# Performance work log

Hardware: AMD Instinct MI355X
Metric: run time of the kernel (lower is better)

The kernel has to match this reference:

```python
"""Hybrid decoder trunk: DEPTH layers, each with a parallel-branch token-mixing sub-layer and a squared-ReLU MLP, both sandwich RMS-normalised.

Token-mixing sub-layer (all branches read the same pre-normed input h):
  one combined input projection h @ w_in whose columns are partitioned into
    [RG-LRU x-branch | RG-LRU gelu gate branch | NSA queries | NSA K/V (compressed, selected, window) |
     NSA branch gates | memory-attention queries | 3 per-channel merge gates]
  A) Griffin recurrent branch: causal depthwise conv (width 4) -> RG-LRU (associative scan) * gelu(gate)
  B) native sparse attention: compressed-block, gathered top-k selected-block and banded sliding-window
     attention (rotary, GQA), combined by per-head sigmoid gates
  C) cross-attention (4 heads) into 256 memory tokens
  each branch -> its own projection to D_MODEL, merged by sigmoid(per-channel gate) weighted sum,
  then one output projection, post-RMSNorm, residual add.
Inputs: x (BATCH, SEQ, D_MODEL) f32, mem (BATCH, 256, D_MODEL) f32, positions (BATCH, SEQ) int32,
        per-layer parameters stacked along a leading DEPTH axis.
Output: (BATCH, SEQ, D_MODEL).
"""
import jax, jax.numpy as jnp
from jax import lax
import numpy as np

D_MODEL = 1024
BATCH = 2
SEQ = 8192
DEPTH = 4

MEM_LEN = 256
D_RNN = D_MODEL
LRU_BLOCKS = 8
LRU_BW = D_RNN // LRU_BLOCKS
CONV_W = 4
LRU_C = 8.0
N_HEADS = 16
HEAD_DIM = 64
N_KV = 4
GROUP = N_HEADS // N_KV
NSA_W = N_HEADS * HEAD_DIM
KV_W = N_KV * HEAD_DIM
CMP_STRIDE = 16
CMP_LEN = 2 * CMP_STRIDE
CMP_HIDDEN = 4 * HEAD_DIM
SEL_LEN = 64
N_SELECT = 16
WINDOW = 512
Q_BLOCK = 128
MEM_HEADS = 4
MEM_HEAD_DIM = D_MODEL // MEM_HEADS
MEM_W = MEM_HEADS * MEM_HEAD_DIM
D_FF = 4 * D_MODEL
ROPE_THETA = 10000.0
EPS = 1e-6
NEG = -1e30
FORCE = 1e4

IN_SPLITS = (D_RNN, D_RNN, NSA_W, 6 * KV_W, 3 * N_HEADS, MEM_W, 3 * D_MODEL)
D_IN = sum(IN_SPLITS)
IN_OFFSETS = tuple(int(v) for v in np.cumsum(IN_SPLITS)[:-1])


def rmsnorm(x, g):
    xf = x.astype(jnp.float32)
    y = xf * lax.rsqrt(jnp.mean(xf * xf, axis=-1, keepdims=True) + EPS)
    return (y * g.astype(jnp.float32)).astype(x.dtype)


def rope(x, pos):
    hd = x.shape[-1]
    half = hd // 2
    inv = ROPE_THETA ** (-jnp.arange(half, dtype=jnp.float32) * 2.0 / hd)
    ang = pos.astype(jnp.float32)[..., None] * inv
    cos = jnp.cos(ang)[:, :, None, :]
    sin = jnp.sin(ang)[:, :, None, :]
    xf = x.astype(jnp.float32)
    x1, x2 = xf[..., :half], xf[..., half:]
    return jnp.concatenate([x1 * cos - x2 * sin, x2 * cos + x1 * sin], axis=-1).astype(x.dtype)


def masked_softmax(sc, mask):
    sc = jnp.where(mask, sc.astype(jnp.float32), NEG)
    m = jnp.max(sc, axis=-1, keepdims=True)
    p = jnp.where(mask, jnp.exp(sc - m), 0.0)
    return p / jnp.maximum(jnp.sum(p, axis=-1, keepdims=True), 1e-30)


def block_diag_linear(x, w, b):
    B_, S_, C = x.shape
    xb = x.reshape(B_, S_, LRU_BLOCKS, LRU_BW)
    return (jnp.einsum('bsnc,ncd->bsnd', xb, w) + b).reshape(B_, S_, C)


def rglru_branch(xr, yr, conv_w, conv_b, wr, br, wi, bi, lam):
    xc = lax.conv_general_dilated(
        xr, conv_w[:, None, :], window_strides=(1,), padding=[(CONV_W - 1, 0)],
        dimension_numbers=('NWC', 'WIO', 'NWC'), feature_group_count=D_RNN) + conv_b
    r = jax.nn.sigmoid(block_diag_linear(xc, wr, br))
    i = jax.nn.sigmoid(block_diag_linear(xc, wi, bi))
    log_a = -LRU_C * jax.nn.softplus(-lam.astype(jnp.float32)) * r.astype(jnp.float32)
    a = jnp.exp(log_a)
    b = jnp.sqrt(-jnp.expm1(2.0 * log_a)) * (i * xc).astype(jnp.float32)

    def combine(left, right):
        a1, b1 = left
        a2, b2 = right
        return a1 * a2, a2 * b1 + b2

    _, h = lax.associative_scan(combine, (a, b), axis=1)
    return h.astype(xr.dtype) * jax.nn.gelu(yr)


def nsa_branch(q, kv, gates, positions, cmp_pe, cmp_w1, cmp_b1, cmp_w2):
    B_, S_, _ = q.shape
    n_cmp = S_ // CMP_STRIDE - 1
    n_sel = S_ // SEL_LEN
    top_n = min(N_SELECT, n_sel)
    n_qblk = S_ // Q_BLOCK
    scale = HEAD_DIM ** -0.5

    q = rope(q.reshape(B_, S_, N_HEADS, HEAD_DIM), positions)
    q = q.reshape(B_, S_, N_KV, GROUP, HEAD_DIM).transpose(0, 2, 3, 1, 4)
    kv = kv.reshape(B_, S_, 6, N_KV, HEAD_DIM)
    k_c, v_c, k_s, v_s, k_w, v_w = [kv[:, :, j] for j in range(6)]

    def compress(t, j):
        chunks = t.reshape(B_, S_ // CMP_STRIDE, CMP_STRIDE, N_KV, HEAD_DIM)
        blocks = jnp.concatenate([chunks[:, :-1], chunks[:, 1:]], axis=2)
        blocks = blocks + cmp_pe[j][None, None, :, None, :]
        flat = blocks.transpose(0, 1, 3, 2, 4).reshape(B_, n_cmp, N_KV, CMP_LEN * HEAD_DIM)
        hid = jax.nn.gelu(flat @ cmp_w1[j] + cmp_b1[j])
        return hid @ cmp_w2[j]

    cmp_end = jnp.arange(n_cmp) * CMP_STRIDE + CMP_LEN - 1
    k_cmp = rope(compress(k_c, 0), positions[:, cmp_end]).transpose(0, 2, 1, 3)
    v_cmp = compress(v_c, 1).transpose(0, 2, 1, 3)

    k_sel = rope(k_s, positions).transpose(0, 2, 1, 3).reshape(B_, N_KV, n_sel, SEL_LEN, HEAD_DIM)
    v_sel = v_s.transpose(0, 2, 1, 3).reshape(B_, N_KV, n_sel, SEL_LEN, HEAD_DIM)
    c0 = jnp.arange(n_cmp)[:, None] * CMP_STRIDE
    s0 = jnp.arange(n_sel)[None, :] * SEL_LEN
    overlap = jnp.clip(jnp.minimum(c0 + CMP_LEN, s0 + SEL_LEN) - jnp.maximum(c0, s0), 0, None).astype(jnp.float32) / CMP_LEN

    pad = ((0, 0), (0, 0), (WINDOW, 0), (0, 0))
    k_win = jnp.pad(rope(k_w, positions).transpose(0, 2, 1, 3), pad)
    v_win = jnp.pad(v_w.transpose(0, 2, 1, 3), pad)

    g = jax.nn.sigmoid(gates.astype(jnp.float32)).reshape(B_, S_, N_KV, GROUP, 3).transpose(0, 2, 3, 1, 4)
    bi = jnp.arange(B_)[:, None, None, None]
    gi = jnp.arange(N_KV)[None, :, None, None]
    blk = jnp.arange(n_sel)

    def one_block(i):
        s = i * Q_BLOCK
        t = s + jnp.arange(Q_BLOCK)
        qb = lax.dynamic_slice_in_dim(q, s, Q_BLOCK, axis=3)
        gb = lax.dynamic_slice_in_dim(g, s, Q_BLOCK, axis=3)
        sc = jnp.einsum('bgrqd,bgcd->bgrqc', qb, k_cmp) * scale
        p_c = masked_softmax(sc, cmp_end[None, :] <= t[:, None])
        o_c = jnp.einsum('bgrqc,bgcd->bgrqd', p_c.astype(v_cmp.dtype), v_cmp)
        imp = jnp.einsum('bgrqc,cj->bgqj', p_c, overlap)
        forced = (blk[None, :] == 0) | (blk[None, :] == (t // SEL_LEN)[:, None])
        causal_blk = blk[None, :] * SEL_LEN <= t[:, None]
        imp = jnp.where(forced, FORCE, jnp.where(causal_blk, imp, -FORCE))
        _, idx = lax.top_k(imp, top_n)
        k_g = k_sel[bi, gi, idx].reshape(B_, N_KV, Q_BLOCK, top_n * SEL_LEN, HEAD_DIM)
        v_g = v_sel[bi, gi, idx].reshape(B_, N_KV, Q_BLOCK, top_n * SEL_LEN, HEAD_DIM)
        kpos = (idx[..., None] * SEL_LEN + jnp.arange(SEL_LEN)).reshape(B_, N_KV, Q_BLOCK, top_n * SEL_LEN)
        sc = jnp.einsum('bgrqd,bgqkd->bgrqk', qb, k_g) * scale
        p_s = masked_softmax(sc, (kpos <= t[:, None])[:, :, None])
        o_s = jnp.einsum('bgrqk,bgqkd->bgrqd', p_s.astype(v_g.dtype), v_g)
        k_wb = lax.dynamic_slice_in_dim(k_win, s, Q_BLOCK + WINDOW, axis=2)
        v_wb = lax.dynamic_slice_in_dim(v_win, s, Q_BLOCK + WINDOW, axis=2)
        wpos = s - WINDOW + jnp.arange(Q_BLOCK + WINDOW)
        wmask = (wpos[None, :] <= t[:, None]) & (wpos[None, :] > t[:, None] - WINDOW) & (wpos[None, :] >= 0)
        sc = jnp.einsum('bgrqd,bgkd->bgrqk', qb, k_wb) * scale
        p_w = masked_softmax(sc, wmask)
        o_w = jnp.einsum('bgrqk,bgkd->bgrqd', p_w.astype(v_wb.dtype), v_wb)
        o = gb[..., 0:1] * o_c + gb[..., 1:2] * o_s + gb[..., 2:3] * o_w
        return o.astype(q.dtype)

    out = lax.map(one_block, jnp.arange(n_qblk))
    return out.transpose(1, 0, 4, 2, 3, 5).reshape(B_, S_, NSA_W)


def memory_branch(qm, mem, ln_g, w_kv):
    B_, S_, _ = qm.shape
    M_ = mem.shape[1]
    kv = (rmsnorm(mem, ln_g) @ w_kv).reshape(B_, M_, 2, MEM_HEADS, MEM_HEAD_DIM)
    k, v = kv[:, :, 0], kv[:, :, 1]
    q = qm.reshape(B_, S_, MEM_HEADS, MEM_HEAD_DIM)
    sc = jnp.einsum('bshd,bmhd->bhsm', q, k) * (MEM_HEAD_DIM ** -0.5)
    p = jax.nn.softmax(sc.astype(jnp.float32), axis=-1)
    o = jnp.einsum('bhsm,bmhd->bshd', p.astype(v.dtype), v)
    return o.reshape(B_, S_, MEM_W)


def setup_inputs(seed: int = 0) -> dict:
    key = jax.random.key(seed)
    ks = iter(jax.random.split(key, 40))
    f32 = jnp.float32

    def nrm(shape, fan_in):
        return jax.random.normal(next(ks), shape, f32) * (fan_in ** -0.5)

    def gain(shape):
        return 1.0 + 0.05 * jax.random.normal(next(ks), shape, f32)

    def small(shape, s=0.02):
        return s * jax.random.normal(next(ks), shape, f32)

    x = jax.random.normal(next(ks), (BATCH, SEQ, D_MODEL), f32)
    mem = jax.random.normal(next(ks), (BATCH, MEM_LEN, D_MODEL), f32)
    positions = jnp.broadcast_to(jnp.arange(SEQ, dtype=jnp.int32)[None, :], (BATCH, SEQ))
    u = jax.random.uniform(next(ks), (DEPTH, D_RNN), f32, minval=0.9, maxval=0.999)
    sa = u ** (1.0 / LRU_C)
    lru_lambda = jnp.log(sa) - jnp.log1p(-sa)
    return {
        "x": x,
        "mem": mem,
        "positions": positions,
        "ln_mix_pre": gain((DEPTH, D_MODEL)),
        "w_in": nrm((DEPTH, D_MODEL, D_IN), D_MODEL),
        "conv_w": nrm((DEPTH, CONV_W, D_RNN), CONV_W),
        "conv_b": small((DEPTH, D_RNN)),
        "lru_wr": nrm((DEPTH, LRU_BLOCKS, LRU_BW, LRU_BW), LRU_BW),
        "lru_br": small((DEPTH, LRU_BLOCKS, LRU_BW)),
        "lru_wi": nrm((DEPTH, LRU_BLOCKS, LRU_BW, LRU_BW), LRU_BW),
        "lru_bi": small((DEPTH, LRU_BLOCKS, LRU_BW)),
        "lru_lambda": lru_lambda,
        "cmp_pe": small((DEPTH, 2, CMP_LEN, HEAD_DIM), 0.1),
        "cmp_w1": nrm((DEPTH, 2, CMP_LEN * HEAD_DIM, CMP_HIDDEN), CMP_LEN * HEAD_DIM),
        "cmp_b1": small((DEPTH, 2, CMP_HIDDEN)),
        "cmp_w2": nrm((DEPTH, 2, CMP_HIDDEN, HEAD_DIM), CMP_HIDDEN),
        "ln_mem": gain((DEPTH, D_MODEL)),
        "w_mem_kv": nrm((DEPTH, D_MODEL, 2 * MEM_W), D_MODEL),
        "w_br_rnn": nrm((DEPTH, D_RNN, D_MODEL), D_RNN),
        "w_br_nsa": nrm((DEPTH, NSA_W, D_MODEL), NSA_W),
        "w_br_mem": nrm((DEPTH, MEM_W, D_MODEL), MEM_W),
        "w_out": nrm((DEPTH, D_MODEL, D_MODEL), D_MODEL),
        "ln_mix_post": gain((DEPTH, D_MODEL)),
        "ln_mlp_pre": gain((DEPTH, D_MODEL)),
        "mlp_w1": nrm((DEPTH, D_MODEL, D_FF), D_MODEL),
        "mlp_w2": nrm((DEPTH, D_FF, D_MODEL), D_FF),
        "ln_mlp_post": gain((DEPTH, D_MODEL)),
    }


def reference(x, mem, positions, ln_mix_pre, w_in, conv_w, conv_b, lru_wr, lru_br, lru_wi, lru_bi,
              lru_lambda, cmp_pe, cmp_w1, cmp_b1, cmp_w2, ln_mem, w_mem_kv, w_br_rnn, w_br_nsa,
              w_br_mem, w_out, ln_mix_post, ln_mlp_pre, mlp_w1, mlp_w2, ln_mlp_post):
    for l in range(DEPTH):
        h = rmsnorm(x, ln_mix_pre[l])
        proj = h @ w_in[l]
        xr, yr, q, kv, g_nsa, qm, g_merge = jnp.split(proj, IN_OFFSETS, axis=-1)
        o_a = rglru_branch(xr, yr, conv_w[l], conv_b[l], lru_wr[l], lru_br[l],
                           lru_wi[l], lru_bi[l], lru_lambda[l])
        o_b = nsa_branch(q, kv, g_nsa, positions, cmp_pe[l], cmp_w1[l], cmp_b1[l], cmp_w2[l])
        o_c = memory_branch(qm, mem, ln_mem[l], w_mem_kv[l])
        ga, gb, gc = jnp.split(jax.nn.sigmoid(g_merge), 3, axis=-1)
        merged = ga * (o_a @ w_br_rnn[l]) + gb * (o_b @ w_br_nsa[l]) + gc * (o_c @ w_br_mem[l])
        x = x + rmsnorm(merged @ w_out[l], ln_mix_post[l])
        h = rmsnorm(x, ln_mlp_pre[l])
        x = x + rmsnorm(jnp.square(jax.nn.relu(h @ mlp_w1[l])) @ mlp_w2[l], ln_mlp_post[l])
    return x
```

## Files before the change

kernel.hip:

```cpp
#include <hip/hip_runtime.h>
#include <hip/hip_cooperative_groups.h>
#include <cstdint>
#include <cstdio>
namespace cg = cooperative_groups;

#define LAS __attribute__((address_space(3)))
#define DI __device__ __forceinline__
typedef unsigned short bf16_t;
typedef short bf16x8 __attribute__((ext_vector_type(8)));
typedef short s16x4 __attribute__((ext_vector_type(4)));
typedef float f32x4 __attribute__((ext_vector_type(4)));
typedef float f32x16 __attribute__((ext_vector_type(16)));
typedef float f32x2 __attribute__((ext_vector_type(2)));
typedef unsigned u32x4 __attribute__((ext_vector_type(4)));
typedef unsigned u32x2 __attribute__((ext_vector_type(2)));
typedef __bf16 bf16x2v __attribute__((ext_vector_type(2)));
typedef unsigned long long u64;

constexpr int T_ = 16384, S_ = 8192, D_ = 1024, FF_ = 4096, LDP = 8960, NLAYER = 4;
constexpr int C_XR = 0, C_YR = 1024, C_Q = 2048, C_KC = 3072, C_VC = 3328, C_KS = 3584, C_VS = 3840, C_KW = 4096, C_VW = 4352,
              C_QM = 4608, C_GM = 5632, C_GN = 8704;
constexpr float EPS = 1e-6f;
constexpr float LOG2E = 1.4426950408889634f;

constexpr size_t al256(size_t x) { return (x + 255) & ~(size_t)255; }
constexpr size_t WS_PROJ = 0;
constexpr size_t WS_WIN = al256(WS_PROJ + (size_t)(T_ + 64) * LDP * 2);
constexpr size_t WS_WMKV = WS_WIN + (size_t)LDP * 1024 * 2;
constexpr size_t WS_WBRA = WS_WMKV + (size_t)2048 * 1024 * 2;
constexpr size_t WS_WBRB = WS_WBRA + (size_t)1024 * 1024 * 2;
constexpr size_t WS_WBRC = WS_WBRB + (size_t)1024 * 1024 * 2;
constexpr size_t WS_WOUT = WS_WBRC + (size_t)1024 * 1024 * 2;
constexpr size_t WS_WM1 = WS_WOUT + (size_t)1024 * 1024 * 2;
constexpr size_t WS_WM2 = WS_WM1 + (size_t)4096 * 1024 * 2;
constexpr size_t WS_WC1 = WS_WM2 + (size_t)4096 * 1024 * 2;
constexpr size_t WS_WC2 = WS_WC1 + (size_t)2 * 256 * 2048 * 2;
constexpr size_t WS_WLRU = WS_WC2 + (size_t)2 * 256 * 256 * 2;
constexpr size_t WS_H = WS_WLRU + (size_t)2048 * 128 * 2;
constexpr size_t WS_VTS = WS_H + (size_t)T_ * 1024 * 2;
constexpr size_t WS_VTW = WS_VTS + (size_t)8 * 64 * S_ * 2;
constexpr size_t WS_XC = WS_VTW + (size_t)8 * 64 * S_ * 2;
constexpr size_t WS_RI = WS_XC + (size_t)T_ * 1024 * 2;
constexpr size_t WS_HID = WS_RI + (size_t)T_ * 2048 * 2;
constexpr size_t WS_CRAW = WS_HID + (size_t)8192 * 256 * 2;
constexpr size_t WS_KCMP = WS_CRAW + (size_t)8192 * 64 * 4;
constexpr size_t WS_VTCMP = WS_KCMP + (size_t)8 * 512 * 64 * 2;
constexpr size_t WS_MEMN = WS_VTCMP + (size_t)8 * 512 * 64 * 2;
constexpr size_t WS_KMEM = WS_MEMN + (size_t)512 * 1024 * 2;
constexpr size_t WS_VTMEM = WS_KMEM + (size_t)512 * 1024 * 2;
constexpr size_t WS_SCA = WS_VTMEM + (size_t)512 * 1024 * 2;
constexpr size_t WS_SCH = WS_SCA + (size_t)2 * 128 * 1024 * 4;
constexpr size_t WS_CBP = WS_SCH + (size_t)2 * 128 * 1024 * 4;
constexpr size_t WS_CBIAS = WS_CBP + (size_t)16 * 512 * 4;
constexpr size_t WS_KF = al256(WS_CBIAS + 512 * 4);
constexpr size_t WS_BAR = WS_KF + (size_t)8 * 64 * S_ * 2;
constexpr size_t WS_END = WS_BAR + 16384;
constexpr int L_BARST = 147392;

#ifndef GREP
#define GREP 1
#endif
constexpr int LDS_BYTES = 147456;

DI unsigned f2bf(float f) { unsigned u = __builtin_bit_cast(unsigned, f); return (u + 0x7fffu + ((u >> 16) & 1u)) >> 16; }
DI unsigned pk2(float lo, float hi) { f32x2 f = {lo, hi}; bf16x2v r = __builtin_convertvector(f, bf16x2v); return __builtin_bit_cast(unsigned, r); }
DI float bf2f(unsigned short b) { return __builtin_bit_cast(float, (unsigned)b << 16); }
DI float bflo(unsigned w) { return __builtin_bit_cast(float, w << 16); }
DI float bfhi(unsigned w) { return __builtin_bit_cast(float, w & 0xffff0000u); }
DI float fexp2(float x) { return __builtin_amdgcn_exp2f(x); }
DI float sigmoidf_(float x) { return 1.0f / (1.0f + fexp2(-x * LOG2E)); }
DI float gelu_tanh(float x) { const float z = 0.7978845608028654f * (x + 0.044715f * x * x * x); return x / (1.0f + fexp2(-2.0f * LOG2E * z)); }
DI float shx(float v, int mask, int lane) { return __builtin_bit_cast(float, __builtin_amdgcn_ds_bpermute((lane ^ mask) << 2, __builtin_bit_cast(int, v))); }
DI u64 shx64(u64 v, int mask, int lane) { const int a = (lane ^ mask) << 2; const unsigned lo = (unsigned)__builtin_amdgcn_ds_bpermute(a, (int)(unsigned)v), hi = (unsigned)__builtin_amdgcn_ds_bpermute(a, (int)(unsigned)(v >> 32)); return ((u64)hi << 32) | lo; }
DI unsigned pk4_fp8(float a, float b, float c, float d) { int w = 0; w = __builtin_amdgcn_cvt_pk_fp8_f32(a, b, w, false); w = __builtin_amdgcn_cvt_pk_fp8_f32(c, d, w, true); return (unsigned)w; }
DI long mk64(unsigned lo, unsigned hi) { return (long)(((u64)hi << 32) | (u64)lo); }
DI int opaque_s(int v) { asm volatile("" : "+s"(v)); return v; }
DI float wave_sum(float v, int lane) {
#pragma unroll
    for (int o = 1; o < 64; o <<= 1) v += shx(v, o, lane);
    return v;
}

namespace pg8 {
constexpr int BM = 256, BK = 64, HALF = 128, HTB = HALF * BK * 2, STAGE_BYTES = 8 * HTB, NXCD = 8, WGM = 8;
__host__ __device__ __forceinline__ int lds_byte(int r, int c) { const int st = (r >> 4) * 2 + (c >> 5), rr = r & 15, cc = c & 31, ob = rr * 64 + cc * 2; return st * 1024 + (ob ^ (((ob >> 9) & 1) << 5)); }
__host__ __device__ __forceinline__ void stage_rc(int b, int& R, int& C) { const int st = b / 1024, sb = b % 1024, swz = sb ^ (((sb >> 9) & 1) << 5); R = (st >> 1) * 16 + swz / 64; C = (st & 1) * 32 + (swz % 64) / 2; }
__host__ __device__ __forceinline__ int perm32(int rho) { const int n = rho >> 4, i = rho & 15; return 8 * (i >> 2) + 4 * n + (i & 3); }

struct Unit { int pm, pn; unsigned aoff, boff; };
struct Gemm { const bf16_t* A; const bf16_t* Bt; int lda, ldb, K, kstepA, kstepB; };

struct Sched {
    int nM, nN, G, c, kind, mdiv; unsigned a0, sAm, sAn, b0, sBn, sBb;
    DI bool next(int i, Unit& u) const {
        const long L = (long)i * G + c; const int nwg = nM * nN; if (L >= nwg) return false;
        int wgid = (int)L; { const int q = nwg / NXCD, r = nwg % NXCD, xcd = wgid % NXCD, off = wgid / NXCD; wgid = (xcd < r ? xcd * (q + 1) : r * (q + 1) + (xcd - r) * q) + off; }
        const int nig = WGM * nN, gid = wgid / nig, fm = gid * WGM, gsz = (nM - fm) < WGM ? (nM - fm) : WGM;
        const int pm = fm + ((wgid % nig) % gsz), pn = (wgid % nig) / gsz;
        u.pm = pm; u.pn = pn;
        if (kind == 1) {
            const int j = pm >> 4, b = (pm >> 3) & 1, g = (pm >> 1) & 3, ch = pm & 1;
            u.aoff = (unsigned)(((b * S_ + ch * 4096) * LDP + C_KC + j * 256 + g * 64) * 2); u.boff = (unsigned)(j * 256 * 2048 * 2);
        } else { const unsigned bb = (unsigned)(pm / mdiv); u.aoff = a0 + (unsigned)pm * sAm + (unsigned)pn * sAn; u.boff = b0 + (unsigned)pn * sBn + bb * sBb; }
        return true;
    }
};

DI unsigned cvt_pk_bf16(float lo, float hi) { return pk2(lo, hi); }

struct EpiBf16 {
    static constexpr bool PERM = true;
    bf16_t* O; int ldc; int act; float scale; const float* bias; int oc0;
    DI void operator()(const f32x4 (&acc)[2][2][4][2], const Unit& u, int wr, int wc, int fr, int fq) const {
        const int row0 = u.pm * 256 + wr * 64 + fr, col0 = oc0 + u.pn * 256 + wc * 32 + 8 * fq, bc0 = (u.pm >> 4) * 256 + wc * 32 + 8 * fq;
#pragma unroll
        for (int ai = 0; ai < 2; ++ai)
#pragma unroll
            for (int m = 0; m < 4; ++m) { bf16_t* rowp = O + (size_t)(row0 + ai * HALF + m * 16) * ldc + col0;
#pragma unroll
                for (int bj = 0; bj < 2; ++bj) { f32x4 v0 = acc[ai][bj][m][0], v1 = acc[ai][bj][m][1];
                    if (act == 0) { v0 = v0 * scale; v1 = v1 * scale; }
                    else if (act == 1) {
#pragma unroll
                        for (int e = 0; e < 4; ++e) { const float a = fmaxf(v0[e], 0.f), b = fmaxf(v1[e], 0.f); v0[e] = a * a; v1[e] = b * b; } }
                    else { const f32x4 b0 = *(const f32x4*)(bias + bc0 + bj * HALF), b1 = *(const f32x4*)(bias + bc0 + bj * HALF + 4);
#pragma unroll
                        for (int e = 0; e < 4; ++e) { v0[e] = gelu_tanh(v0[e] + b0[e]); v1[e] = gelu_tanh(v1[e] + b1[e]); } }
                    u32x4 w; w.x = cvt_pk_bf16(v0[0], v0[1]); w.y = cvt_pk_bf16(v0[2], v0[3]); w.z = cvt_pk_bf16(v1[0], v1[1]); w.w = cvt_pk_bf16(v1[2], v1[3]);
                    *(u32x4*)(rowp + bj * HALF) = w; } }
    }
};
struct EpiF32 {
    static constexpr bool PERM = false;
    float* O; int ldc; int ncol;
    DI void operator()(const f32x4 (&acc)[2][2][4][2], const Unit& u, int wr, int wc, int fr, int fq) const {
        const int row0 = u.pm * 256 + wr * 64 + fr, col0 = u.pn * 256 + wc * 32 + 4 * fq;
#pragma unroll
        for (int ai = 0; ai < 2; ++ai)
#pragma unroll
            for (int m = 0; m < 4; ++m) { float* rowp = O + (size_t)(row0 + ai * HALF + m * 16) * ldc;
#pragma unroll
                for (int bj = 0; bj < 2; ++bj)
#pragma unroll
                    for (int n = 0; n < 2; ++n) { const int c = col0 + bj * HALF + n * 16; if (c < ncol) *(f32x4*)(rowp + c) = acc[ai][bj][m][n]; } }
    }
};
struct EpiMerge {
    static constexpr bool PERM = false;
    const bf16_t* gate; int ldg; float* M; bf16_t* Hout; int mode;
    DI void operator()(const f32x4 (&acc)[2][2][4][2], const Unit& u, int wr, int wc, int fr, int fq) const {
        const int row0 = u.pm * 256 + wr * 64 + fr, col0 = u.pn * 256 + wc * 32 + 4 * fq;
#pragma unroll
        for (int ai = 0; ai < 2; ++ai)
#pragma unroll
            for (int m = 0; m < 4; ++m) { const size_t r = (size_t)(row0 + ai * HALF + m * 16);
#pragma unroll
                for (int bj = 0; bj < 2; ++bj)
#pragma unroll
                    for (int n = 0; n < 2; ++n) { const int c = col0 + bj * HALF + n * 16;
                        const u32x2 gw = *(const u32x2*)(gate + r * ldg + c);
                        f32x4 g; g[0] = sigmoidf_(bflo(gw.x)); g[1] = sigmoidf_(bfhi(gw.x)); g[2] = sigmoidf_(bflo(gw.y)); g[3] = sigmoidf_(bfhi(gw.y));
                        f32x4 v = acc[ai][bj][m][n] * g;
                        float* mp = M + r * 1024 + c;
                        if (mode != 0) v = v + *(const f32x4*)mp;
                        if (mode != 2) *(f32x4*)mp = v;
                        else { u32x2 w; w.x = cvt_pk_bf16(v[0], v[1]); w.y = cvt_pk_bf16(v[2], v[3]); *(u32x2*)(Hout + r * 1024 + c) = w; } } }
    }
};

template <class Epi>
DI void gemm_phase(LAS unsigned char* lds, const Gemm g, const Sched& S, const Epi& E) {
    int tid = threadIdx.x; asm volatile("" : "+v"(tid));
    const int wid = __builtin_amdgcn_readfirstlane(tid >> 6), lane = tid & 63, wr = wid >> 2, wc = wid & 3, fr = lane & 15, fq = lane >> 4;
    const int nt = opaque_s(g.K / BK);
    unsigned voffA[2], voffB[2];
#pragma unroll
    for (int i = 0; i < 2; ++i) { int R, C; stage_rc(tid * 16 + i * 8192, R, C); const int Rb = Epi::PERM ? ((R & ~31) + perm32(R & 31)) : R;
        voffA[i] = (unsigned)(R * g.lda + C) * 2u; voffB[i] = (unsigned)(Rb * g.ldb + C) * 2u; }
    const size_t kstepA = (size_t)g.kstepA, kstepB = (size_t)g.kstepB;
    const size_t hstepA = (size_t)HALF * g.lda * 2, hstepB = (size_t)HALF * g.ldb * 2;
    const unsigned ldsw = (unsigned)wid * 1024u;
    const int aoff = lds_byte(wr * 64 + fr, fq * 8), boff = lds_byte(wc * 32 + fr, fq * 8);
#define PG8_SA(b, h) (((b) * 2 + (h)) * HTB)
#define PG8_SB(b, h) ((4 + (b) * 2 + (h)) * HTB)
#define PG8_STAGE(bufoff, gbase, voff) do { _Pragma("unroll") for (int _i = 0; _i < 2; ++_i) \
        __builtin_amdgcn_global_load_lds((const unsigned*)((const char*)(gbase) + (voff)[_i]), (LAS unsigned*)(lds + (bufoff) + ldsw + _i * 8192), 16, 0, 0); } while (0)
#define PG8_LDA(dst, b, h) do { _Pragma("unroll") for (int m = 0; m < 4; ++m) _Pragma("unroll") for (int k = 0; k < 2; ++k) dst[m][k] = *(const LAS bf16x8*)(lds + PG8_SA(b, h) + aoff + m * 2048 + k * 1024); } while (0)
#define PG8_LDB(dst, b, h) do { _Pragma("unroll") for (int n = 0; n < 2; ++n) _Pragma("unroll") for (int k = 0; k < 2; ++k) dst[n][k] = *(const LAS bf16x8*)(lds + PG8_SB(b, h) + boff + n * 2048 + k * 1024); } while (0)
#define PG8_MMA(ai, bj, At, Bt) do { __builtin_amdgcn_s_setprio(1); _Pragma("unroll") for (int m = 0; m < 4; ++m) _Pragma("unroll") for (int n = 0; n < 2; ++n) _Pragma("unroll") for (int k = 0; k < 2; ++k) \
        acc[ai][bj][m][n] = __builtin_amdgcn_mfma_f32_16x16x32_bf16(Bt[n][k], At[m][k], acc[ai][bj][m][n], 0, 0, 0); __builtin_amdgcn_s_setprio(0); } while (0)
#define PG8_WAIT_V(n) asm volatile("s_waitcnt vmcnt(" #n ")" ::: "memory")
#define PG8_WAIT_L(n) asm volatile("s_waitcnt lgkmcnt(" #n ")" ::: "memory")
#define PG8_BAR __builtin_amdgcn_s_barrier()
#define PG8_SCHED __builtin_amdgcn_sched_barrier(0)
    Unit cur, nxt; int ui = 0;
    if (!S.next(0, cur)) return;
    f32x4 acc[2][2][4][2];
#pragma unroll
    for (int a = 0; a < 2; ++a)
#pragma unroll
        for (int b = 0; b < 2; ++b)
#pragma unroll
            for (int m = 0; m < 4; ++m)
#pragma unroll
                for (int n = 0; n < 2; ++n) acc[a][b][m][n] = (f32x4){0.f, 0.f, 0.f, 0.f};
    bf16x8 At[4][2], B0[2][2], B1[2][2];
    const char* cA = (const char*)g.A + cur.aoff; const char* cB = (const char*)g.Bt + cur.boff;
    PG8_STAGE(PG8_SB(0, 0), cB, voffB); PG8_STAGE(PG8_SB(0, 1), cB + hstepB, voffB); PG8_STAGE(PG8_SA(0, 0), cA, voffA); PG8_STAGE(PG8_SA(0, 1), cA + hstepA, voffA);
    if (wr == 1) PG8_BAR;
    PG8_WAIT_V(2); PG8_BAR;
    PG8_STAGE(PG8_SB(1, 0), cB + kstepB, voffB); PG8_STAGE(PG8_SA(1, 0), cA + kstepA, voffA); PG8_STAGE(PG8_SB(1, 1), cB + hstepB + kstepB, voffB);
    PG8_WAIT_V(6); PG8_BAR;
    for (;;) {
        const bool has_next = S.next(ui + 1, nxt);
        const char* nA = has_next ? (const char*)g.A + nxt.aoff : cA; const char* nB = has_next ? (const char*)g.Bt + nxt.boff : cB;
        for (int t = 0; t < nt; t += 2) {
            const bool last = (t == nt - 2);
            const char* a1 = cA + (size_t)(t + 1) * kstepA;
            const char* a2 = last ? nA : cA + (size_t)(t + 2) * kstepA; const char* b2 = last ? nB : cB + (size_t)(t + 2) * kstepB;
            const char* a3 = a2 + kstepA; const char* b3 = b2 + kstepB;
            PG8_LDB(B0, 0, 0); PG8_LDB(B1, 0, 1); PG8_SCHED; PG8_LDA(At, 0, 0); PG8_STAGE(PG8_SA(1, 1), a1 + hstepA, voffA);
            PG8_WAIT_V(8); PG8_WAIT_L(0); PG8_BAR; PG8_MMA(0, 0, At, B0); PG8_MMA(0, 1, At, B1); PG8_BAR; PG8_SCHED;
            PG8_LDA(At, 0, 1); PG8_STAGE(PG8_SB(0, 0), b2, voffB); PG8_STAGE(PG8_SB(0, 1), b2 + hstepB, voffB); PG8_STAGE(PG8_SA(0, 0), a2, voffA);
            PG8_WAIT_V(8); PG8_WAIT_L(0); PG8_BAR; PG8_MMA(1, 0, At, B0); PG8_MMA(1, 1, At, B1); PG8_BAR; PG8_SCHED;
            PG8_LDB(B0, 1, 0); PG8_LDB(B1, 1, 1); PG8_SCHED; PG8_LDA(At, 1, 0); PG8_STAGE(PG8_SA(0, 1), a2 + hstepA, voffA);
            PG8_WAIT_V(8); PG8_WAIT_L(0); PG8_BAR; PG8_MMA(0, 0, At, B0); PG8_MMA(0, 1, At, B1); PG8_BAR; PG8_SCHED;
            PG8_LDA(At, 1, 1); PG8_STAGE(PG8_SB(1, 0), b3, voffB); PG8_STAGE(PG8_SB(1, 1), b3 + hstepB, voffB); PG8_STAGE(PG8_SA(1, 0), a3, voffA);
            PG8_WAIT_V(8); PG8_WAIT_L(0); PG8_BAR; PG8_MMA(1, 0, At, B0); PG8_MMA(1, 1, At, B1); PG8_BAR; PG8_SCHED;
        }
        if (wr == 0) PG8_BAR;
        E(acc, cur, wr, wc, fr, fq);
        if (!has_next) break;
#pragma unroll
        for (int a = 0; a < 2; ++a)
#pragma unroll
            for (int b = 0; b < 2; ++b)
#pragma unroll
                for (int m = 0; m < 4; ++m)
#pragma unroll
                    for (int n = 0; n < 2; ++n) acc[a][b][m][n] = (f32x4){0.f, 0.f, 0.f, 0.f};
        cur = nxt; cA = nA; cB = nB; ++ui;
        if (wr == 1) PG8_BAR;
    }
    PG8_WAIT_V(0);
    PG8_BAR;
#undef PG8_SA
#undef PG8_SB
#undef PG8_STAGE
#undef PG8_LDA
#undef PG8_LDB
#undef PG8_MMA
#undef PG8_WAIT_V
#undef PG8_WAIT_L
#undef PG8_BAR
#undef PG8_SCHED
}
}


#define XB_TMO      128
#define XB_XCNT(j)  (256  + 64 * (j))
#define XB_XSUB(j)  (1280 + 64 * (j))
#define XB_XGEN(j)  (2304 + 64 * (j))
#define XB_TOP      3328
#define XB_TOPGEN   3392
#define XCD_BAR_WORDS 3456
#define XB_SPIN_CAP (1u << 22)
DI unsigned xb_ld(unsigned* p)              { return __hip_atomic_load(p, __ATOMIC_RELAXED, __HIP_MEMORY_SCOPE_AGENT); }
DI unsigned xb_add(unsigned* p, unsigned v) { return __hip_atomic_fetch_add(p, v, __ATOMIC_RELAXED, __HIP_MEMORY_SCOPE_AGENT); }
DI unsigned xb_xcc_id() { return (unsigned)__builtin_amdgcn_s_getreg((3 << 11) | 20) & 0xFu; }
#define XB_SPIN(cond, bar) do { unsigned _sp = 0; while (cond) { __builtin_amdgcn_s_sleep(1); \
    if ((++_sp & 255u) == 0u) { if (xb_ld(&(bar)[XB_TMO])) break; if (_sp > XB_SPIN_CAP) { atomicAdd(&(bar)[XB_TMO], 1u); break; } } } } while (0)
DI void xcd_barrier_complete(unsigned* bar, unsigned x, unsigned& nloc, unsigned& nx) {
    const unsigned G = gridDim.x * gridDim.y * gridDim.z;
    unsigned sum, cnt, mine, sp = 0u;
    for (;;) {
        sum = 0u; cnt = 0u; mine = 0u;
#pragma unroll
        for (unsigned j = 0; j < 16; ++j) { const unsigned c = xb_ld(&bar[XB_XCNT(j)]); sum += c; cnt += (c > 0u) ? 1u : 0u; mine = (j == x) ? c : mine; }
        if (sum == G) break;
        __builtin_amdgcn_s_sleep(1);
        if ((++sp & 255u) == 0u) { if (xb_ld(&bar[XB_TMO])) break; if (sp > XB_SPIN_CAP) { atomicAdd(&bar[XB_TMO], 1u); break; } }
    }
    nloc = mine > 0u ? mine : 1u; nx = cnt > 0u ? cnt : 1u;
}
DI void xcd_barrier(unsigned* bar, volatile LAS unsigned* st) {
    asm volatile("s_waitcnt vmcnt(0)" ::: "memory");
    __syncthreads();
    if (threadIdx.x == 0) {
        __builtin_amdgcn_s_waitcnt(0);
        const unsigned x = xb_xcc_id();
        unsigned nloc = st[0], nx = st[1];
        if (nloc == 0u) { xcd_barrier_complete(bar, x, nloc, nx); st[0] = nloc; st[1] = nx; }
        const unsigned old = xb_add(&bar[XB_XSUB(x)], 1u);
        const unsigned gen = old / nloc;
        if (old + 1u == (gen + 1u) * nloc) {
            __builtin_amdgcn_fence(__ATOMIC_RELEASE, "agent");
            asm volatile("s_waitcnt vmcnt(0)" ::: "memory");
            const unsigned og = xb_add(&bar[XB_TOP], 1u);
            const unsigned tg = og / nx;
            if (og + 1u == (tg + 1u) * nx) xb_add(&bar[XB_TOPGEN], 1u);
            else XB_SPIN(xb_ld(&bar[XB_TOPGEN]) == tg, bar);
            __builtin_amdgcn_fence(__ATOMIC_ACQUIRE, "agent");
            xb_add(&bar[XB_XGEN(x)], 1u);
            asm volatile("s_waitcnt vmcnt(0)" ::: "memory");
        } else {
            XB_SPIN(xb_ld(&bar[XB_XGEN(x)]) == gen, bar);
            __builtin_amdgcn_fence(__ATOMIC_ACQUIRE, "agent");
            asm volatile("s_waitcnt vmcnt(0)" ::: "memory");
        }
    }
    __syncthreads();
}

struct Params {
    const float* x; const float* mem; const int* pos;
    const float* ln_mix_pre; const float* w_in; const float* conv_w; const float* conv_b;
    const float* lru_wr; const float* lru_br; const float* lru_wi; const float* lru_bi; const float* lru_lambda;
    const float* cmp_pe; const float* cmp_w1; const float* cmp_b1; const float* cmp_w2;
    const float* ln_mem; const float* w_mem_kv; const float* w_br_rnn; const float* w_br_nsa; const float* w_br_mem; const float* w_out;
    const float* ln_mix_post; const float* ln_mlp_pre; const float* mlp_w1; const float* mlp_w2; const float* ln_mlp_post;
    float* out; unsigned char* ws;
};
typedef const __attribute__((address_space(4))) Params* PP;
#define PPOPAQ() asm volatile("" : "+s"(pp))

DI void tr_item(const float* W, int ldw, int srccol, int valid, int k0, bf16_t* WT, int ldt, int drow0, LAS float* scr, int lane) {
    const int c32 = lane & 31;
#pragma unroll 8
    for (int i = 0; i < 32; ++i) { const int kk = 2 * i + (lane >> 5); float v = 0.f; if (c32 < valid) v = W[(size_t)(k0 + kk) * ldw + srccol + c32]; scr[kk * 33 + c32] = v; }
    __builtin_amdgcn_s_waitcnt(0xc07f); asm volatile("s_waitcnt lgkmcnt(0)" ::: "memory");
    const int c = lane & 7;
#pragma unroll
    for (int j = 0; j < 4; ++j) { const int n = (lane >> 3) + 8 * j; const LAS float* s = scr + (8 * c) * 33 + n;
        u32x4 o; o.x = pk2(s[0 * 33], s[1 * 33]); o.y = pk2(s[2 * 33], s[3 * 33]); o.z = pk2(s[4 * 33], s[5 * 33]); o.w = pk2(s[6 * 33], s[7 * 33]);
        *(u32x4*)(WT + (size_t)(drow0 + n) * ldt + k0 + 8 * c) = o; }
    asm volatile("s_waitcnt lgkmcnt(0)" ::: "memory");
}

DI void prep_phase(PP pp, int l, LAS unsigned char* lds) {
    PPOPAQ();
    int tid = threadIdx.x; asm volatile("" : "+v"(tid));
    const int lane = tid & 63, wave = __builtin_amdgcn_readfirstlane(tid >> 6);
    const int G_ = opaque_s((int)gridDim.x), bx_ = opaque_s((int)blockIdx.x);
    const int gw = bx_ * 8 + wave, NGW = G_ * 8, gtid = bx_ * 512 + tid, NT = G_ * 512;
    (void)lane; (void)wave; (void)gw; (void)NGW; (void)gtid; (void)NT;
    LAS float* scr = (LAS float*)(lds + wave * 8704);
    unsigned char* ws = pp->ws;
    const float* w_in = pp->w_in + (size_t)l * 1024 * 8752;
    constexpr int I_IN = 16 * 280, I_MKV = 16 * 64, I_BR = 16 * 32, I_M1 = 16 * 128, I_M2 = 64 * 32, I_C1 = 2 * 32 * 8, I_C2 = 2 * 4 * 8, I_LRU = 2 * 8 * 2 * 4;
    constexpr int NITEMS = I_IN + I_MKV + 4 * I_BR + I_M1 + I_M2 + I_C1 + I_C2 + I_LRU;
    for (int it = gw; it < NITEMS; it += NGW) {
        int r = it;
        if (r < I_IN) { const int kb = r / 280, nb = r % 280, n0 = 32 * nb; int src, valid = 32;
            if (n0 < 4608) src = n0; else if (n0 < 5632) src = n0 - 4608 + 4656; else if (n0 < 8704) src = n0 - 5632 + 5680;
            else { src = n0 - 8704 + 4608; valid = 48 - (n0 - 8704); valid = valid < 0 ? 0 : (valid > 32 ? 32 : valid); if (valid == 0) src = 0; }
            tr_item(w_in, 8752, src, valid, 64 * kb, (bf16_t*)(ws + WS_WIN), 1024, n0, scr, lane); continue; } r -= I_IN;
        if (r < I_MKV) { tr_item(pp->w_mem_kv + (size_t)l * 1024 * 2048, 2048, 32 * (r % 64), 32, 64 * (r / 64), (bf16_t*)(ws + WS_WMKV), 1024, 32 * (r % 64), scr, lane); continue; } r -= I_MKV;
        if (r < I_BR) { tr_item(pp->w_br_rnn + (size_t)l * 1024 * 1024, 1024, 32 * (r % 32), 32, 64 * (r / 32), (bf16_t*)(ws + WS_WBRA), 1024, 32 * (r % 32), scr, lane); continue; } r -= I_BR;
        if (r < I_BR) { tr_item(pp->w_br_nsa + (size_t)l * 1024 * 1024, 1024, 32 * (r % 32), 32, 64 * (r / 32), (bf16_t*)(ws + WS_WBRB), 1024, 32 * (r % 32), scr, lane); continue; } r -= I_BR;
        if (r < I_BR) { tr_item(pp->w_br_mem + (size_t)l * 1024 * 1024, 1024, 32 * (r % 32), 32, 64 * (r / 32), (bf16_t*)(ws + WS_WBRC), 1024, 32 * (r % 32), scr, lane); continue; } r -= I_BR;
        if (r < I_BR) { tr_item(pp->w_out + (size_t)l * 1024 * 1024, 1024, 32 * (r % 32), 32, 64 * (r / 32), (bf16_t*)(ws + WS_WOUT), 1024, 32 * (r % 32), scr, lane); continue; } r -= I_BR;
        if (r < I_M1) { tr_item(pp->mlp_w1 + (size_t)l * 1024 * 4096, 4096, 32 * (r % 128), 32, 64 * (r / 128), (bf16_t*)(ws + WS_WM1), 1024, 32 * (r % 128), scr, lane); continue; } r -= I_M1;
        if (r < I_M2) { tr_item(pp->mlp_w2 + (size_t)l * 4096 * 1024, 1024, 32 * (r % 32), 32, 64 * (r / 32), (bf16_t*)(ws + WS_WM2), 4096, 32 * (r % 32), scr, lane); continue; } r -= I_M2;
        if (r < I_C1) { const int j = r / 256, q = r % 256;
            tr_item(pp->cmp_w1 + ((size_t)l * 2 + j) * 2048 * 256, 256, 32 * (q % 8), 32, 64 * (q / 8), (bf16_t*)(ws + WS_WC1) + (size_t)j * 256 * 2048, 2048, 32 * (q % 8), scr, lane); continue; } r -= I_C1;
        if (r < I_C2) { const int j = r / 32, q = r % 32; const int n0 = 32 * (q % 8);
            tr_item(pp->cmp_w2 + ((size_t)l * 2 + j) * 256 * 64, 64, n0 < 64 ? n0 : 0, n0 < 64 ? 32 : 0, 64 * (q / 8), (bf16_t*)(ws + WS_WC2) + (size_t)j * 256 * 256, 256, n0, scr, lane); continue; } r -= I_C2;
        { const int ri = r / 64, q = r % 64, blk = q / 8, q2 = q % 8;
            const float* W = (ri == 0 ? pp->lru_wr : pp->lru_wi) + ((size_t)l * 8 + blk) * 128 * 128;
            tr_item(W, 128, 32 * (q2 % 4), 32, 64 * (q2 / 4), (bf16_t*)(ws + WS_WLRU), 128, blk * 256 + ri * 128 + 32 * (q2 % 4), scr, lane); }
    }
    for (int m = gw; m < 512; m += NGW) {
        const f32x4* xr = (const f32x4*)(pp->mem + (size_t)m * 1024) + lane; const f32x4* gr = (const f32x4*)(pp->ln_mem + (size_t)l * 1024) + lane;
        f32x4 v[4]; float s = 0.f;
#pragma unroll
        for (int j = 0; j < 4; ++j) { v[j] = xr[64 * j]; s += (v[j].x * v[j].x + v[j].y * v[j].y) + (v[j].z * v[j].z + v[j].w * v[j].w); }
        const float rs = 1.0f / sqrtf(wave_sum(s, lane) * (1.f / 1024.f) + EPS);
        u32x2* o8 = (u32x2*)((bf16_t*)(ws + WS_MEMN) + (size_t)m * 1024) + lane;
#pragma unroll
        for (int j = 0; j < 4; ++j) { const f32x4 g = gr[64 * j]; u32x2 w; w.x = pk2(v[j].x * rs * g.x, v[j].y * rs * g.y); w.y = pk2(v[j].z * rs * g.z, v[j].w * rs * g.w); o8[64 * j] = w; }
    }
    {
        const int gt = gw * 64 + lane;
        if (gt < 16 * 512) { const int prt = gt / 512, jn = gt % 512, j = jn / 256, n = jn % 256;
            const float* w1 = pp->cmp_w1 + ((size_t)l * 2 + j) * 2048 * 256 + n; const float* pe = pp->cmp_pe + ((size_t)l * 2 + j) * 2048;
            float s = 0.f;
            for (int k = prt * 128; k < prt * 128 + 128; ++k) s += pe[k] * w1[(size_t)k * 256];
            ((float*)(ws + WS_CBP))[gt] = s; }
    }
}

DI void row_phase(const float* xin, const float* y, const float* gpost, float* xout, const float* gnext, bf16_t* hout) {
    int tid = threadIdx.x; asm volatile("" : "+v"(tid));
    const int lane = tid & 63, wave = __builtin_amdgcn_readfirstlane(tid >> 6);
    const int G_ = opaque_s((int)gridDim.x), bx_ = opaque_s((int)blockIdx.x);
    const int gw = bx_ * 8 + wave, NGW = G_ * 8, gtid = bx_ * 512 + tid, NT = G_ * 512;
    (void)lane; (void)wave; (void)gw; (void)NGW; (void)gtid; (void)NT;
    for (int m = gw; m < T_; m += NGW) {
        const f32x4* xr = (const f32x4*)(xin + (size_t)m * 1024) + lane;
        f32x4 v[4];
#pragma unroll
        for (int j = 0; j < 4; ++j) v[j] = xr[64 * j];
        if (y) {
            const f32x4* yr = (const f32x4*)(y + (size_t)m * 1024) + lane; const f32x4* gr = (const f32x4*)gpost + lane;
            f32x4 w[4]; float s = 0.f;
#pragma unroll
            for (int j = 0; j < 4; ++j) { w[j] = yr[64 * j]; s += (w[j].x * w[j].x + w[j].y * w[j].y) + (w[j].z * w[j].z + w[j].w * w[j].w); }
            const float rs = 1.0f / sqrtf(wave_sum(s, lane) * (1.f / 1024.f) + EPS);
            f32x4* xo = (f32x4*)(xout + (size_t)m * 1024) + lane;
#pragma unroll
            for (int j = 0; j < 4; ++j) { v[j] = v[j] + w[j] * rs * gr[64 * j]; xo[64 * j] = v[j]; }
        }
        if (hout) {
            float s = 0.f;
#pragma unroll
            for (int j = 0; j < 4; ++j) s += (v[j].x * v[j].x + v[j].y * v[j].y) + (v[j].z * v[j].z + v[j].w * v[j].w);
            const float rs = 1.0f / sqrtf(wave_sum(s, lane) * (1.f / 1024.f) + EPS);
            const f32x4* gr = (const f32x4*)gnext + lane; u32x2* o8 = (u32x2*)(hout + (size_t)m * 1024) + lane;
#pragma unroll
            for (int j = 0; j < 4; ++j) { const f32x4 g = gr[64 * j]; u32x2 w; w.x = pk2(v[j].x * rs * g.x, v[j].y * rs * g.y); w.y = pk2(v[j].z * rs * g.z, v[j].w * rs * g.w); o8[64 * j] = w; }
        }
    }
}

DI void rope8(u32x4& lo, u32x4& hi, float pos, int d0, float scale) {
    unsigned* pl = (unsigned*)&lo; unsigned* ph = (unsigned*)&hi;
    float x1[8], x2[8];
#pragma unroll
    for (int e = 0; e < 4; ++e) { x1[2 * e] = bflo(pl[e]); x1[2 * e + 1] = bfhi(pl[e]); x2[2 * e] = bflo(ph[e]); x2[2 * e + 1] = bfhi(ph[e]); }
#pragma unroll
    for (int e = 0; e < 8; ++e) {
        const float inv = fexp2(-(float)(d0 + e) * 0.41524101186092029f);
        const float ang = pos * inv;
        const double rev = (double)ang * 0.15915494309189535; const float fr = (float)(rev - __builtin_rint(rev));
        const float sn = __builtin_amdgcn_sinf(fr), cs = __builtin_amdgcn_cosf(fr);
        const float a = (x1[e] * cs - x2[e] * sn) * scale, b = (x2[e] * cs + x1[e] * sn) * scale; x1[e] = a; x2[e] = b;
    }
#pragma unroll
    for (int e = 0; e < 4; ++e) { pl[e] = pk2(x1[2 * e], x1[2 * e + 1]); ph[e] = pk2(x2[2 * e], x2[2 * e + 1]); }
}

DI void postproj_phase(PP pp, int l) {
    PPOPAQ();
    int tid = threadIdx.x; asm volatile("" : "+v"(tid));
    const int lane = tid & 63, wave = __builtin_amdgcn_readfirstlane(tid >> 6);
    const int G_ = opaque_s((int)gridDim.x), bx_ = opaque_s((int)blockIdx.x);
    const int gw = bx_ * 8 + wave, NGW = G_ * 8, gtid = bx_ * 512 + tid, NT = G_ * 512;
    (void)lane; (void)wave; (void)gw; (void)NGW; (void)gtid; (void)NT;
    unsigned char* ws = pp->ws; bf16_t* PROJ = (bf16_t*)(ws + WS_PROJ);
    {
        const float* cw = pp->conv_w + (size_t)l * 4 * 1024; const float* cb = pp->conv_b + (size_t)l * 1024; bf16_t* XC = (bf16_t*)(ws + WS_XC);
        for (int i = gtid; i < T_ * 128; i += NT) { const int t = i >> 7, c8 = (i & 127) * 8, ts = t & (S_ - 1);
            float acc[8];
#pragma unroll
            for (int e = 0; e < 8; ++e) acc[e] = cb[c8 + e];
#pragma unroll
            for (int w = 0; w < 4; ++w) { if (ts - 3 + w >= 0) { const u32x4 xv = *(const u32x4*)(PROJ + (size_t)(t - 3 + w) * LDP + C_XR + c8); const unsigned* xp = (const unsigned*)&xv;
                    const f32x4 k0 = *(const f32x4*)(cw + w * 1024 + c8), k1 = *(const f32x4*)(cw + w * 1024 + c8 + 4);
                    acc[0] += k0.x * bflo(xp[0]); acc[1] += k0.y * bfhi(xp[0]); acc[2] += k0.z * bflo(xp[1]); acc[3] += k0.w * bfhi(xp[1]);
                    acc[4] += k1.x * bflo(xp[2]); acc[5] += k1.y * bfhi(xp[2]); acc[6] += k1.z * bflo(xp[3]); acc[7] += k1.w * bfhi(xp[3]); } }
            u32x4 o; o.x = pk2(acc[0], acc[1]); o.y = pk2(acc[2], acc[3]); o.z = pk2(acc[4], acc[5]); o.w = pk2(acc[6], acc[7]);
            *(u32x4*)(XC + (size_t)t * 1024 + c8) = o; }
    }
    for (int i = gtid; i < T_ * 20 * 4; i += NT) { const int t = i / 80, r = i % 80, hd = r >> 2, d0 = (r & 3) * 8;
        int col; float sc = 1.0f;
        if (hd < 16) { col = C_Q + hd * 64; sc = 0.125f * LOG2E; } else col = C_KW + (hd - 16) * 64;
        bf16_t* base = PROJ + (size_t)t * LDP + col + d0;
        u32x4 lo = *(const u32x4*)base, hi = *(const u32x4*)(base + 32);
        rope8(lo, hi, (float)pp->pos[t], d0, sc);
        *(u32x4*)base = lo; *(u32x4*)(base + 32) = hi; }
    for (int i = gtid; i < 8 * 128 * 2 * 2 * 64; i += NT) { const int ln = i & 63, kp = (i >> 6) & 1, u = (i >> 7) & 1, j = (i >> 8) & 127, bg = i >> 15, b = bg >> 2, g = bg & 3;
        const int n = ln & 31, hh = ln >> 5, t = 64 * j + 32 * u + n;
        const float posf = (float)pp->pos[b * S_ + t];
        u32x4 outw;
#pragma unroll
        for (int q = 0; q < 2; ++q) { const int ks = 2 * kp + q, d0 = 16 * ks + 8 * hh, dl = d0 & 31;
            const bf16_t* base = PROJ + (size_t)(b * S_ + t) * LDP + C_KS + g * 64 + dl;
            u32x4 lo = *(const u32x4*)base, hi = *(const u32x4*)(base + 32);
            rope8(lo, hi, posf, dl, 1.0f);
            const u32x4 r = (d0 < 32) ? lo : hi;
            const unsigned w0 = pk4_fp8(bflo(r.x), bfhi(r.x), bflo(r.y), bfhi(r.y)), w1 = pk4_fp8(bflo(r.z), bfhi(r.z), bflo(r.w), bfhi(r.w));
            if (q == 0) { outw.x = w0; outw.y = w1; } else { outw.z = w0; outw.w = w1; } }
        *(u32x4*)((unsigned char*)(ws + WS_KF) + (size_t)i * 16) = outw; }
    for (int i = gtid; i < 8 * 128 * 2 * 2 * 64; i += NT) { const int ln = i & 63, u = (i >> 6) & 1, ds = (i >> 7) & 1, j = (i >> 8) & 127, bg = i >> 15, b = bg >> 2, g = bg & 3;
        const int n = ln & 31, hh = ln >> 5;
        u32x4 outw;
#pragma unroll
        for (int st = 0; st < 2; ++st) { const int key0 = 64 * j + 32 * u + 16 * st + 4 * hh;
            const bf16_t* src = PROJ + (size_t)(b * S_ + key0) * LDP + C_VS + g * 64 + 32 * ds + n;
            float v[8];
#pragma unroll
            for (int e = 0; e < 8; ++e) v[e] = bf2f(src[(size_t)(e < 4 ? e : e + 4) * LDP]);
            const unsigned w0 = pk4_fp8(v[0], v[1], v[2], v[3]), w1 = pk4_fp8(v[4], v[5], v[6], v[7]);
            if (st == 0) { outw.x = w0; outw.y = w1; } else { outw.z = w0; outw.w = w1; } }
        *(u32x4*)((unsigned char*)(ws + WS_VTS) + (size_t)i * 16) = outw; }
    for (int i = gtid; i < 2 * 4 * 1024 * 64; i += NT) { const int d = i & 63, t8 = (i >> 6) & 1023, g = (i >> 16) & 3, b = (i >> 18) & 1, which = 1;
        const bf16_t* src = PROJ + (size_t)(b * S_ + t8 * 8) * LDP + (which ? C_VW : C_VS) + g * 64 + d;
        unsigned short v[8];
#pragma unroll
        for (int e = 0; e < 8; ++e) v[e] = src[(size_t)e * LDP];
        u32x4 o; o.x = v[0] | ((unsigned)v[1] << 16); o.y = v[2] | ((unsigned)v[3] << 16); o.z = v[4] | ((unsigned)v[5] << 16); o.w = v[6] | ((unsigned)v[7] << 16);
        *(u32x4*)((bf16_t*)(ws + (which ? WS_VTW : WS_VTS)) + ((size_t)(b * 4 + g) * 64 + d) * S_ + t8 * 8) = o; }
    if (gtid < 512) { const float* part = (const float*)(ws + WS_CBP); float s = pp->cmp_b1[(size_t)l * 512 + gtid];
        for (int q = 0; q < 16; ++q) s += part[q * 512 + gtid];
        ((float*)(ws + WS_CBIAS))[gtid] = s; }
}

DI void lru_ab(float rp, float ip, float xc, float cl, float& a, float& bb) {
    const float la = cl * sigmoidf_(rp);
    a = fexp2(la * LOG2E);
    const float x2 = 2.0f * la;
    float om;
    if (x2 > -0.1f) om = -x2 * (1.0f + x2 * (0.5f + x2 * (0.16666667f + x2 * (0.041666668f + x2 * 0.0083333338f)))); else om = 1.0f - a * a;
    bb = sqrtf(om) * sigmoidf_(ip) * xc;
}
DI void scan_phase(PP pp, int l, int pass) {
    PPOPAQ();
    int tid = threadIdx.x; asm volatile("" : "+v"(tid));
    const int G_ = opaque_s((int)gridDim.x), bx_ = opaque_s((int)blockIdx.x);
    unsigned char* ws = pp->ws; const bf16_t* __restrict__ RI = (const bf16_t*)(ws + WS_RI); bf16_t* XC = (bf16_t*)(ws + WS_XC); const bf16_t* __restrict__ PROJ = (const bf16_t*)(ws + WS_PROJ);
    f32x2* SA = (f32x2*)(ws + WS_SCA); f32x2* SH = (f32x2*)(ws + WS_SCH);
    const int ch = 2 * tid, blk = ch >> 7, cc = ch & 127, rcol = blk * 256 + cc;
    const f32x2 lam = *(const f32x2*)(pp->lru_lambda + (size_t)l * 1024 + ch), br = *(const f32x2*)(pp->lru_br + (size_t)l * 1024 + ch), bi = *(const f32x2*)(pp->lru_bi + (size_t)l * 1024 + ch);
    float cl[2];
#pragma unroll
    for (int e = 0; e < 2; ++e) { const float ex = fexp2(-lam[e] * LOG2E);
        const float sp = (ex < 0.05f) ? ex * (1.0f - ex * (0.5f - ex * (0.33333334f - ex * (0.25f - ex * (0.2f - ex * 0.16666667f))))) : ((-lam[e] > 20.f) ? -lam[e] : 0.6931471805599453f * __builtin_amdgcn_logf(1.0f + ex));
        cl[e] = -8.0f * sp; }
    for (int u = bx_; u < 256; u += G_) { const int b = u >> 7, k = u & 127;
        const size_t row0 = (size_t)b * S_ + k * 64;
        if (pass == 0) {
            float A0 = 1.f, H0 = 0.f, A1 = 1.f, H1 = 0.f;
            for (int s8 = 0; s8 < 64; s8 += 8) { unsigned rw[8], iw[8], xw[8];
#pragma unroll
                for (int e = 0; e < 8; ++e) { const size_t row = row0 + s8 + e; rw[e] = *(const unsigned*)(RI + row * 2048 + rcol); iw[e] = *(const unsigned*)(RI + row * 2048 + rcol + 128); xw[e] = *(const unsigned*)(XC + row * 1024 + ch); }
#pragma unroll
                for (int e = 0; e < 8; ++e) { float a, bb;
                    lru_ab(bflo(rw[e]) + br[0], bflo(iw[e]) + bi[0], bflo(xw[e]), cl[0], a, bb); A0 *= a; H0 = a * H0 + bb;
                    lru_ab(bfhi(rw[e]) + br[1], bfhi(iw[e]) + bi[1], bfhi(xw[e]), cl[1], a, bb); A1 *= a; H1 = a * H1 + bb; } }
            SA[((size_t)b * 128 + k) * 512 + tid] = (f32x2){A0, A1}; SH[((size_t)b * 128 + k) * 512 + tid] = (f32x2){H0, H1};
        } else {
            float h0 = 0.f, h1 = 0.f;
            const f32x2* __restrict__ sa = SA + (size_t)b * 128 * 512 + tid; const f32x2* __restrict__ sh = SH + (size_t)b * 128 * 512 + tid;
#pragma unroll 16
            for (int q = 0; q < k; ++q) { const f32x2 a = sa[(size_t)q * 512], hh = sh[(size_t)q * 512]; h0 = a[0] * h0 + hh[0]; h1 = a[1] * h1 + hh[1]; }
            for (int s8 = 0; s8 < 64; s8 += 8) { unsigned rw[8], iw[8], xw[8], yw[8];
#pragma unroll
                for (int e = 0; e < 8; ++e) { const size_t row = row0 + s8 + e; rw[e] = *(const unsigned*)(RI + row * 2048 + rcol); iw[e] = *(const unsigned*)(RI + row * 2048 + rcol + 128); xw[e] = *(const unsigned*)(XC + row * 1024 + ch);
                    yw[e] = *(const unsigned*)(PROJ + row * LDP + C_YR + ch); }
#pragma unroll
                for (int e = 0; e < 8; ++e) { float a, bb;
                    lru_ab(bflo(rw[e]) + br[0], bflo(iw[e]) + bi[0], bflo(xw[e]), cl[0], a, bb); h0 = a * h0 + bb;
                    lru_ab(bfhi(rw[e]) + br[1], bfhi(iw[e]) + bi[1], bfhi(xw[e]), cl[1], a, bb); h1 = a * h1 + bb;
                    *(unsigned*)(XC + (row0 + s8 + e) * 1024 + ch) = pk2(h0 * gelu_tanh(bflo(yw[e])), h1 * gelu_tanh(bfhi(yw[e]))); } }
        }
    }
}

DI void memsoftmax_phase(PP pp) {
    PPOPAQ();
    int tid = threadIdx.x; asm volatile("" : "+v"(tid));
    const int lane = tid & 63, wave = __builtin_amdgcn_readfirstlane(tid >> 6);
    const int G_ = opaque_s((int)gridDim.x), bx_ = opaque_s((int)blockIdx.x);
    const int gw = bx_ * 8 + wave, NGW = G_ * 8, gtid = bx_ * 512 + tid, NT = G_ * 512;
    (void)lane; (void)wave; (void)gw; (void)NGW; (void)gtid; (void)NT;
    bf16_t* SP = (bf16_t*)(pp->ws + WS_H);
    for (int m = gw; m < T_; m += NGW) {
        u32x4* ptr = (u32x4*)(SP + (size_t)m * 1024 + lane * 16);
        u32x4 a = ptr[0], b = ptr[1]; const unsigned* pa = (const unsigned*)&a; const unsigned* pb = (const unsigned*)&b;
        float v[16];
#pragma unroll
        for (int e = 0; e < 4; ++e) { v[2 * e] = bflo(pa[e]); v[2 * e + 1] = bfhi(pa[e]); v[8 + 2 * e] = bflo(pb[e]); v[8 + 2 * e + 1] = bfhi(pb[e]); }
        float mx = v[0];
#pragma unroll
        for (int e = 1; e < 16; ++e) mx = fmaxf(mx, v[e]);
#pragma unroll
        for (int o = 1; o < 16; o <<= 1) mx = fmaxf(mx, shx(mx, o, lane));
        float s = 0.f;
#pragma unroll
        for (int e = 0; e < 16; ++e) { v[e] = fexp2(v[e] - mx); s += v[e]; }
#pragma unroll
        for (int o = 1; o < 16; o <<= 1) s += shx(s, o, lane);
        const float inv = 1.0f / s;
        u32x4 oa, ob; unsigned* qa = (unsigned*)&oa; unsigned* qb = (unsigned*)&ob;
#pragma unroll
        for (int e = 0; e < 4; ++e) { qa[e] = pk2(v[2 * e] * inv, v[2 * e + 1] * inv); qb[e] = pk2(v[8 + 2 * e] * inv, v[8 + 2 * e + 1] * inv); }
        ptr[0] = oa; ptr[1] = ob;
    }
}

DI void cmpfinal_phase(PP pp) {
    PPOPAQ();
    int tid = threadIdx.x; asm volatile("" : "+v"(tid));
    const int lane = tid & 63, wave = __builtin_amdgcn_readfirstlane(tid >> 6);
    const int G_ = opaque_s((int)gridDim.x), bx_ = opaque_s((int)blockIdx.x);
    const int gw = bx_ * 8 + wave, NGW = G_ * 8, gtid = bx_ * 512 + tid, NT = G_ * 512;
    (void)lane; (void)wave; (void)gw; (void)NGW; (void)gtid; (void)NT;
    unsigned char* ws = pp->ws; const float* CR = (const float*)(ws + WS_CRAW);
    for (int i = gtid; i < 2 * 4 * 512 * 32; i += NT) { const int d = i & 31, c = (i >> 5) & 511, bg = i >> 14, b = bg >> 2;
        const float* src = CR + ((size_t)bg * 512 + c) * 64; float x1 = src[d], x2 = src[d + 32];
        float o1 = 0.f, o2 = 0.f;
        if (c < 511) { const float pos = (float)pp->pos[b * S_ + 16 * c + 31]; const float inv = fexp2(-(float)d * 0.41524101186092029f); const float ang = pos * inv;
            const double rev = (double)ang * 0.15915494309189535; const float fr = (float)(rev - __builtin_rint(rev));
            const float sn = __builtin_amdgcn_sinf(fr), cs = __builtin_amdgcn_cosf(fr); o1 = x1 * cs - x2 * sn; o2 = x2 * cs + x1 * sn; }
        bf16_t* dst = (bf16_t*)(ws + WS_KCMP) + ((size_t)bg * 512 + c) * 64; dst[d] = (bf16_t)f2bf(o1); dst[d + 32] = (bf16_t)f2bf(o2); }
    for (int i = gtid; i < 2 * 4 * 64 * 512; i += NT) { const int c = i & 511, d = (i >> 9) & 63, bg = i >> 15;
        const float v = (c < 511) ? CR[((size_t)(8 + bg) * 512 + c) * 64 + d] : 0.f;
        ((bf16_t*)(ws + WS_VTCMP))[((size_t)bg * 64 + d) * 512 + c] = (bf16_t)f2bf(v); }
}

constexpr int KSTR = 144, VSTR = 136;
constexpr int L_K = 0, L_V = 2 * 64 * KSTR, L_IMP = L_V + 2 * 64 * VSTR, IMPSTR = 132, L_SEL = L_IMP + 64 * IMPSTR * 4, L_ATT_END = L_SEL + 64 * 16, L_OT = L_ATT_END;
DI int crow(int r, int hi) { return (r & 3) + 8 * (r >> 2) + 4 * hi; }

struct TileSrc { const bf16_t* K; int kstr; const bf16_t* Vt; int vstr; };

template <int MODE>
DI void attn_loop(LAS unsigned char* lds, const TileSrc src, int j0, int j1, const bf16x8 (&qf)[4], f32x16 (&o)[2], float& m_run, float& l_run,
                  int tl, int t, int tb, u64 selLo, u64 selHi, int tid, int wave, int lane) {
    const int n = lane & 31, hh = lane >> 5;
    const int lrow = tid >> 3, lchunk = tid & 7;
    u32x4 kreg, vreg;
    kreg = *(const u32x4*)(src.K + (size_t)(64 * j0 + lrow) * src.kstr + lchunk * 8);
    vreg = *(const u32x4*)(src.Vt + (size_t)lrow * src.vstr + 64 * j0 + lchunk * 8);
    float carry = 0.f;
    int buf = 0;
    for (int j = j0; j <= j1; ++j) {
        LAS unsigned char* Kl = lds + L_K + buf * 64 * KSTR; LAS unsigned char* Vl = lds + L_V + buf * 64 * VSTR;
        *(LAS u32x4*)(Kl + lrow * KSTR + lchunk * 16) = kreg;
        *(LAS u32x2*)(Vl + lrow * VSTR + lchunk * 16) = (u32x2){vreg.x, vreg.y}; *(LAS u32x2*)(Vl + lrow * VSTR + lchunk * 16 + 8) = (u32x2){vreg.z, vreg.w};
        __syncthreads();
        if (j < j1) { kreg = *(const u32x4*)(src.K + (size_t)(64 * (j + 1) + lrow) * src.kstr + lchunk * 8);
                      vreg = *(const u32x4*)(src.Vt + (size_t)lrow * src.vstr + 64 * (j + 1) + lchunk * 8); }
        buf ^= 1;
        bool active = true;
        if (MODE == 2) { const bool bit = ((j < 64 ? selLo : selHi) >> (j & 63)) & 1ull; active = __ballot(bit) != 0ull; }
        if (!active) continue;
        f32x16 s[2];
#pragma unroll
        for (int u = 0; u < 2; ++u) {
#pragma unroll
            for (int e = 0; e < 16; ++e) s[u][e] = 0.f;
#pragma unroll
            for (int ks = 0; ks < 4; ++ks) { const bf16x8 kf = *(const LAS bf16x8*)(Kl + (32 * u + n) * KSTR + (ks * 16 + 8 * hh) * 2);
                s[u] = __builtin_amdgcn_mfma_f32_32x32x16_bf16(kf, qf[ks], s[u], 0, 0, 0); }
        }
        const float NEGINF = -__builtin_inff();
        if (MODE <= 1) { const int cmax = min(510, (t - 31) >> 4);
#pragma unroll
            for (int u = 0; u < 2; ++u)
#pragma unroll
                for (int e = 0; e < 16; ++e) { const int c = 64 * j + 32 * u + crow(e, hh); if (c > cmax) s[u][e] = NEGINF; }
        } else if (MODE == 2) { const bool bit = ((j < 64 ? selLo : selHi) >> (j & 63)) & 1ull; const int lim = (j == tb) ? tl : 64;
#pragma unroll
            for (int u = 0; u < 2; ++u)
#pragma unroll
                for (int e = 0; e < 16; ++e) { const int kk = 32 * u + crow(e, hh); if (!bit || kk > lim) s[u][e] = NEGINF; }
        } else {
#pragma unroll
            for (int u = 0; u < 2; ++u)
#pragma unroll
                for (int e = 0; e < 16; ++e) { const int df = t - (64 * j + 32 * u + crow(e, hh)); if ((unsigned)df >= 512u) s[u][e] = NEGINF; }
        }
        if (MODE == 1) {
            const float msafe = (m_run == NEGINF) ? 0.f : m_run;
#pragma unroll
            for (int u = 0; u < 2; ++u)
#pragma unroll
                for (int e = 0; e < 16; ++e) s[u][e] = fexp2(s[u][e] - msafe) * l_run;
            if (tb >= 16) {
                float w1[8], w2[8], pw2[8];
#pragma unroll
                for (int u = 0; u < 2; ++u)
#pragma unroll
                    for (int gi = 0; gi < 4; ++gi) { const float p0 = s[u][4 * gi], p1 = s[u][4 * gi + 1], p2 = s[u][4 * gi + 2], p3 = s[u][4 * gi + 3];
                        w1[u * 4 + gi] = p0 + p1 + p2 + 0.5f * p3; w2[u * 4 + gi] = 0.5f * p3; }
#pragma unroll
                for (int q = 0; q < 8; ++q) pw2[q] = shx(w2[q], 32, lane);
                float tot[8];
#pragma unroll
                for (int q = 0; q < 8; ++q) { const float prev = (q == 0) ? carry : pw2[q > 0 ? q - 1 : 0]; tot[q] = w1[q] + (hh ? pw2[q] : prev); }
                carry = pw2[7];
#pragma unroll
                for (int q = 0; q < 8; ++q) { float v = tot[q]; v += shx(v, 1, lane); v += shx(v, 2, lane); tot[q] = v; }
                if ((n & 3) == 0) { LAS float* imp = (LAS float*)(lds + L_IMP) + (8 * wave + (n >> 2)) * IMPSTR;
#pragma unroll
                    for (int q = 0; q < 8; ++q) { const int jj = 16 * j + 8 * (q >> 2) + 2 * (q & 3) + hh; if (jj < 128) imp[jj] = tot[q]; } }
            }
        } else {
            float mloc = s[0][0];
#pragma unroll
            for (int u = 0; u < 2; ++u)
#pragma unroll
                for (int e = 0; e < 16; ++e) mloc = fmaxf(mloc, s[u][e]);
            mloc = fmaxf(mloc, shx(mloc, 32, lane));
            const float mnew = fmaxf(m_run, mloc); const float msafe = (mnew == NEGINF) ? 0.f : mnew;
            const float alpha = fexp2(m_run - msafe);
            float ls = 0.f;
#pragma unroll
            for (int u = 0; u < 2; ++u)
#pragma unroll
                for (int e = 0; e < 16; ++e) { s[u][e] = fexp2(s[u][e] - msafe); ls += s[u][e]; }
            l_run = l_run * alpha + ls; m_run = mnew;
            if (MODE != 0) {
#pragma unroll
                for (int ds = 0; ds < 2; ++ds)
#pragma unroll
                    for (int e = 0; e < 16; ++e) o[ds][e] *= alpha;
            }
        }
        if (MODE != 0) {
#pragma unroll
            for (int u = 0; u < 2; ++u)
#pragma unroll
                for (int st = 0; st < 2; ++st) {
                    u32x4 pp; pp.x = pk2(s[u][8 * st], s[u][8 * st + 1]); pp.y = pk2(s[u][8 * st + 2], s[u][8 * st + 3]); pp.z = pk2(s[u][8 * st + 4], s[u][8 * st + 5]); pp.w = pk2(s[u][8 * st + 6], s[u][8 * st + 7]);
                    const bf16x8 pb = __builtin_bit_cast(bf16x8, pp);
#pragma unroll
                    for (int ds = 0; ds < 2; ++ds) { const LAS unsigned char* vp = Vl + (32 * ds + n) * VSTR + (32 * u + 16 * st + 4 * hh) * 2;
                        const u32x2 a0 = *(const LAS u32x2*)vp, a1 = *(const LAS u32x2*)(vp + 16);
                        const u32x4 av = {a0.x, a0.y, a1.x, a1.y};
                        o[ds] = __builtin_amdgcn_mfma_f32_32x32x16_bf16(__builtin_bit_cast(bf16x8, av), pb, o[ds], 0, 0, 0); }
                }
        }
    }
    __syncthreads();
}

DI void sel_direct(const unsigned char* __restrict__ KFb, const unsigned char* __restrict__ VFb, u64 uLo, u64 uHi, const bf16x8 (&qf)[4], f32x16 (&o)[2], float& m_run, float& l_run,
                   int tl, int tb, u64 selLo, u64 selHi, int lane) {
    const int hh = lane >> 5;
    const float NEGINF = -__builtin_inff();
    const unsigned char* kp = KFb + lane * 16;
    const unsigned char* vp = VFb + lane * 16;
    long q8[4];
#pragma unroll
    for (int ks = 0; ks < 4; ++ks) { const u32x4 w = __builtin_bit_cast(u32x4, qf[ks]);
        q8[ks] = mk64(pk4_fp8(bflo(w.x), bfhi(w.x), bflo(w.y), bfhi(w.y)), pk4_fp8(bflo(w.z), bfhi(w.z), bflo(w.w), bfhi(w.w))); }
    u32x4 kc[2][2], kn[2][2];
    int j = (uLo != 0ull) ? __builtin_ctzll(uLo) : 64 + __builtin_ctzll(uHi);
    if (uLo != 0ull) uLo &= uLo - 1ull; else uHi &= uHi - 1ull;
#pragma unroll
    for (int u = 0; u < 2; ++u)
#pragma unroll
        for (int p = 0; p < 2; ++p) kc[u][p] = *(const u32x4*)(kp + (size_t)(((j * 2 + u) * 2 + p) * 1024));
    for (;;) {
        const bool more = (uLo | uHi) != 0ull;
        int jn = j;
        if (more) { jn = (uLo != 0ull) ? __builtin_ctzll(uLo) : 64 + __builtin_ctzll(uHi); if (uLo != 0ull) uLo &= uLo - 1ull; else uHi &= uHi - 1ull;
#pragma unroll
            for (int u = 0; u < 2; ++u)
#pragma unroll
                for (int p = 0; p < 2; ++p) kn[u][p] = *(const u32x4*)(kp + (size_t)(((jn * 2 + u) * 2 + p) * 1024)); }
        u32x4 vf[2][2];
#pragma unroll
        for (int ds = 0; ds < 2; ++ds)
#pragma unroll
            for (int u = 0; u < 2; ++u) vf[ds][u] = *(const u32x4*)(vp + (size_t)(((j * 2 + ds) * 2 + u) * 1024));
        f32x16 s[2];
#pragma unroll
        for (int u = 0; u < 2; ++u) {
#pragma unroll
            for (int e = 0; e < 16; ++e) s[u][e] = 0.f;
#pragma unroll
            for (int p = 0; p < 2; ++p) {
                s[u] = __builtin_amdgcn_mfma_f32_32x32x16_fp8_fp8(mk64(kc[u][p].x, kc[u][p].y), q8[2 * p], s[u], 0, 0, 0);
                s[u] = __builtin_amdgcn_mfma_f32_32x32x16_fp8_fp8(mk64(kc[u][p].z, kc[u][p].w), q8[2 * p + 1], s[u], 0, 0, 0); }
        }
        const bool bit = ((j < 64 ? selLo : selHi) >> (j & 63)) & 1ull;
        if (j == tb) {
#pragma unroll
            for (int u = 0; u < 2; ++u)
#pragma unroll
                for (int e = 0; e < 16; ++e) { const int kk = 32 * u + crow(e, hh); if (kk > tl) s[u][e] = NEGINF; }
        }
        float mloc = fmaxf(s[0][0], s[1][0]);
#pragma unroll
        for (int e = 1; e < 16; ++e) mloc = fmaxf(mloc, fmaxf(s[0][e], s[1][e]));
        mloc = fmaxf(mloc, shx(mloc, 32, lane));
        const float mnew = bit ? fmaxf(m_run, mloc) : m_run;
        const float msafe = (mnew == NEGINF) ? 0.f : mnew;
        const float alpha = fexp2(m_run - msafe);
        const float sub = bit ? msafe - 8.0f : __builtin_inff();
        float ls = 0.f;
#pragma unroll
        for (int u = 0; u < 2; ++u)
#pragma unroll
            for (int e = 0; e < 16; ++e) { s[u][e] = fexp2(s[u][e] - sub); ls += s[u][e]; }
        l_run = l_run * alpha + ls; m_run = mnew;
        if (__ballot(alpha != 1.0f) != 0ull) {
#pragma unroll
            for (int ds = 0; ds < 2; ++ds)
#pragma unroll
                for (int e = 0; e < 16; ++e) o[ds][e] *= alpha;
        }
#pragma unroll
        for (int u = 0; u < 2; ++u)
#pragma unroll
            for (int st = 0; st < 2; ++st) {
                const long pb = mk64(pk4_fp8(s[u][8 * st], s[u][8 * st + 1], s[u][8 * st + 2], s[u][8 * st + 3]), pk4_fp8(s[u][8 * st + 4], s[u][8 * st + 5], s[u][8 * st + 6], s[u][8 * st + 7]));
#pragma unroll
                for (int ds = 0; ds < 2; ++ds) { const long av = st == 0 ? mk64(vf[ds][u].x, vf[ds][u].y) : mk64(vf[ds][u].z, vf[ds][u].w);
                    o[ds] = __builtin_amdgcn_mfma_f32_32x32x16_fp8_fp8(av, pb, o[ds], 0, 0, 0); }
            }
        if (!more) break;
#pragma unroll
        for (int u = 0; u < 2; ++u)
#pragma unroll
            for (int p = 0; p < 2; ++p) kc[u][p] = kn[u][p];
        j = jn;
    }
}

DI void attn_phase(PP pp, LAS unsigned char* lds, bool do_store) {
    PPOPAQ();
    int tid = threadIdx.x; asm volatile("" : "+v"(tid));
    const int lane = tid & 63, wave = __builtin_amdgcn_readfirstlane(tid >> 6);
    const int G_ = opaque_s((int)gridDim.x), bx_ = opaque_s((int)blockIdx.x);
    const int gw = bx_ * 8 + wave, NGW = G_ * 8, gtid = bx_ * 512 + tid, NT = G_ * 512;
    (void)lane; (void)wave; (void)gw; (void)NGW; (void)gtid; (void)NT;
    unsigned char* ws = pp->ws; bf16_t* PROJ = (bf16_t*)(ws + WS_PROJ);
    const int n = lane & 31, hh = lane >> 5, G = G_;
    for (int it = 0; it < 4; ++it) {
        const int cc = (it & 1) ? (G - 1 - bx_) : bx_;
        const int rho = it * G + cc; if (rho >= 1024) continue;
        const int tb = 127 - (rho >> 3), bg = rho & 7, b = bg >> 2, g = bg & 3;
        const int t0 = 64 * tb, tl = 8 * wave + (n >> 2), r = n & 3, t = t0 + tl;
        const size_t trow = (size_t)b * S_ + t;
        bf16_t* qptr = PROJ + trow * LDP + C_Q + (4 * g + r) * 64;
        bf16x8 qf[4];
#pragma unroll
        for (int ks = 0; ks < 4; ++ks) qf[ks] = *(const bf16x8*)(qptr + ks * 16 + 8 * hh);
        f32x16 o[2];
        LAS float* OT = (LAS float*)(lds + L_OT) + wave * 2048 + lane;
        for (int i = tid; i < 64 * IMPSTR; i += 512) ((LAS float*)(lds + L_IMP))[i] = 0.f;
        {
            TileSrc src{(const bf16_t*)(ws + WS_KCMP) + (size_t)bg * 512 * 64, 64, (const bf16_t*)(ws + WS_VTCMP) + (size_t)bg * 64 * 512, 512};
            int nvalid = (t0 + 32) / 16 + 1; if (nvalid > 511) nvalid = 511;
            const int j1 = (nvalid - 1) >> 6;
            float m = -__builtin_inff(), l = 0.f;
            attn_loop<0>(lds, src, 0, j1, qf, o, m, l, tl, t, tb, 0ull, 0ull, tid, wave, lane);
            l += shx(l, 32, lane);
            float inv = 1.0f / fmaxf(l, 1e-30f);
#pragma unroll
            for (int ds = 0; ds < 2; ++ds)
#pragma unroll
                for (int e = 0; e < 16; ++e) o[ds][e] = 0.f;
            attn_loop<1>(lds, src, 0, j1, qf, o, m, inv, tl, t, tb, 0ull, 0ull, tid, wave, lane);
#pragma unroll
            for (int ds = 0; ds < 2; ++ds)
#pragma unroll
                for (int e = 0; e < 16; ++e) OT[(ds * 16 + e) * 64] = o[ds][e];
        }
        {
            const int tok = tid >> 3, prt = tid & 7;
            unsigned mk[4] = {0u, 0u, 0u, 0u};
            if (tb < 16) { mk[0] = (tb == 31) ? 0xffffffffu : ((2u << tb) - 1u); }
            else {
                const LAS float* imp = (const LAS float*)(lds + L_IMP) + tok * IMPSTR + 16 * prt;
                u64 keys[16];
#pragma unroll
                for (int e = 0; e < 16; ++e) { const int j = 16 * prt + e; const unsigned bits = __builtin_bit_cast(unsigned, imp[e]);
                    keys[e] = (j >= 1 && j <= tb - 1) ? (((u64)(bits + 1u) << 32) | (u64)(127 - j)) : 0ull; }
                mk[0] = 1u; mk[tb >> 5] |= 1u << (tb & 31);
                for (int round = 0; round < 14; ++round) {
                    u64 best = keys[0];
#pragma unroll
                    for (int e = 1; e < 16; ++e) best = keys[e] > best ? keys[e] : best;
#pragma unroll
                    for (int o2 = 1; o2 < 8; o2 <<= 1) { const u64 other = shx64(best, o2, lane); best = other > best ? other : best; }
                    if (best != 0ull) { const int jw = 127 - (int)(best & 127ull);
                        mk[0] |= (jw < 32) ? (1u << (jw & 31)) : 0u; mk[1] |= (jw >= 32 && jw < 64) ? (1u << (jw & 31)) : 0u;
                        mk[2] |= (jw >= 64 && jw < 96) ? (1u << (jw & 31)) : 0u; mk[3] |= (jw >= 96) ? (1u << (jw & 31)) : 0u; }
#pragma unroll
                    for (int e = 0; e < 16; ++e) if (keys[e] == best) keys[e] = 0ull;
                }
            }
            if (prt == 0) { LAS unsigned* sm = (LAS unsigned*)(lds + L_SEL) + tok * 4; sm[0] = mk[0]; sm[1] = mk[1]; sm[2] = mk[2]; sm[3] = mk[3]; }
            __syncthreads();
        }
        u64 selLo, selHi;
        { const LAS unsigned* sm = (const LAS unsigned*)(lds + L_SEL) + tl * 4; selLo = (u64)sm[0] | ((u64)sm[1] << 32); selHi = (u64)sm[2] | ((u64)sm[3] << 32); }
        {
            TileSrc src{PROJ + (size_t)b * S_ * LDP + C_KS + g * 64, LDP, (const bf16_t*)(ws + WS_VTS) + (size_t)bg * 64 * S_, S_};
            float m = -__builtin_inff(), l = 0.f;
#pragma unroll
            for (int ds = 0; ds < 2; ++ds)
#pragma unroll
                for (int e = 0; e < 16; ++e) o[ds][e] = 0.f;
            u64 uLo = 0ull, uHi = 0ull;
            { const LAS unsigned* sm = (const LAS unsigned*)(lds + L_SEL) + 8 * wave * 4;
#pragma unroll
              for (int i = 0; i < 8; ++i) { uLo |= (u64)sm[4 * i] | ((u64)sm[4 * i + 1] << 32); uHi |= (u64)sm[4 * i + 2] | ((u64)sm[4 * i + 3] << 32); } }
            uLo = ((u64)(unsigned)__builtin_amdgcn_readfirstlane((int)(unsigned)(uLo >> 32)) << 32) | (unsigned)__builtin_amdgcn_readfirstlane((int)(unsigned)uLo);
            uHi = ((u64)(unsigned)__builtin_amdgcn_readfirstlane((int)(unsigned)(uHi >> 32)) << 32) | (unsigned)__builtin_amdgcn_readfirstlane((int)(unsigned)uHi);
            sel_direct((const unsigned char*)(ws + WS_KF) + (size_t)bg * 128 * 4096, (const unsigned char*)(ws + WS_VTS) + (size_t)bg * 128 * 4096, uLo, uHi, qf, o, m, l, tl, tb, selLo, selHi, lane);
            __syncthreads();
            l += shx(l, 32, lane);
            const float f = sigmoidf_(bf2f(PROJ[((size_t)b * S_ + t) * LDP + C_GN + g * 12 + r * 3 + 1])) / (sigmoidf_(bf2f(PROJ[((size_t)b * S_ + t) * LDP + C_GN + g * 12 + r * 3])) * fmaxf(l, 1e-30f));
#pragma unroll
            for (int ds = 0; ds < 2; ++ds)
#pragma unroll
                for (int e = 0; e < 16; ++e) OT[(ds * 16 + e) * 64] += f * o[ds][e];
        }
        {
            TileSrc src{PROJ + (size_t)b * S_ * LDP + C_KW + g * 64, LDP, (const bf16_t*)(ws + WS_VTW) + (size_t)bg * 64 * S_, S_};
            float m = -__builtin_inff(), l = 0.f;
#pragma unroll
            for (int ds = 0; ds < 2; ++ds)
#pragma unroll
                for (int e = 0; e < 16; ++e) o[ds][e] = 0.f;
            attn_loop<3>(lds, src, tb >= 8 ? tb - 8 : 0, tb, qf, o, m, l, tl, t, tb, 0ull, 0ull, tid, wave, lane);
            l += shx(l, 32, lane);
            const float f = sigmoidf_(bf2f(PROJ[((size_t)b * S_ + t) * LDP + C_GN + g * 12 + r * 3 + 2])) / (sigmoidf_(bf2f(PROJ[((size_t)b * S_ + t) * LDP + C_GN + g * 12 + r * 3])) * fmaxf(l, 1e-30f));
#pragma unroll
            for (int ds = 0; ds < 2; ++ds)
#pragma unroll
                for (int e = 0; e < 16; ++e) OT[(ds * 16 + e) * 64] += f * o[ds][e];
        }
        if (do_store) {
            int ln2 = lane; asm volatile("" : "+v"(ln2));
            const int n2 = ln2 & 31, h2 = ln2 >> 5, t2 = t0 + 8 * wave + (n2 >> 2), r2 = n2 & 3;
            bf16_t* rowp = PROJ + ((size_t)b * S_ + t2) * LDP;
            const float gcv = sigmoidf_(bf2f(rowp[C_GN + g * 12 + r2 * 3]));
            bf16_t* op = rowp + C_Q + (4 * g + r2) * 64 + 4 * h2;
#pragma unroll
            for (int ds = 0; ds < 2; ++ds)
#pragma unroll
                for (int gi = 0; gi < 4; ++gi) { const float* dummy = nullptr; (void)dummy; u32x2 w; w.x = pk2(gcv * OT[(ds * 16 + 4 * gi) * 64], gcv * OT[(ds * 16 + 4 * gi + 1) * 64]); w.y = pk2(gcv * OT[(ds * 16 + 4 * gi + 2) * 64], gcv * OT[(ds * 16 + 4 * gi + 3) * 64]);
                    *(u32x2*)(op + 32 * ds + 8 * gi) = w; }
        }
    }
}

__global__ void __launch_bounds__(512, 2) fwd_megakernel(Params p) {
    extern __shared__ __attribute__((aligned(16))) unsigned char lds_raw[];
    LAS unsigned char* lds = (LAS unsigned char*)lds_raw;
    cg::grid_group grid = cg::this_grid();
    const int G = gridDim.x, bx = blockIdx.x;
    PP pp = (PP)__builtin_amdgcn_kernarg_segment_ptr();
    volatile LAS unsigned* barst = (volatile LAS unsigned*)(lds + L_BARST);
    if (threadIdx.x == 0) { barst[0] = 0u; barst[1] = 0u; (void)xb_add((unsigned*)(pp->ws + WS_BAR) + XB_XCNT(xb_xcc_id()), 1u); }
    __syncthreads();
#define GSYNC() xcd_barrier((unsigned*)(ws + WS_BAR), barst)
#define ws (pp->ws)
#define PROJ ((bf16_t*)(ws + WS_PROJ))
#define H ((bf16_t*)(ws + WS_H))
#define XC ((bf16_t*)(ws + WS_XC))
#define Y ((float*)(ws + WS_RI))
    const int BIG = 1 << 30;

#ifndef NO_PREP
    prep_phase(pp, 0, lds);
#endif
#ifndef NO_ROW
    row_phase(pp->x, nullptr, nullptr, nullptr, pp->ln_mix_pre, H);
#endif
    grid.sync();

    for (int l = 0; l < NLAYER; ++l) {
        PPOPAQ();
        using pg8::Gemm; using pg8::Sched; using pg8::EpiBf16; using pg8::EpiF32; using pg8::EpiMerge;
#ifndef NO_G1
        for (int r_ = 0; r_ < opaque_s(GREP); ++r_) {
        pg8::gemm_phase<EpiBf16>(lds, Gemm{H, (const bf16_t*)(ws + WS_WIN), 1024, 1024, 1024, 128, 128},
            Sched{64, 35, opaque_s(G), opaque_s(bx), 0, BIG, 0u, 256u * 1024 * 2, 0u, 0u, 256u * 1024 * 2, 0u}, EpiBf16{PROJ, LDP, 0, 1.0f, nullptr, 0});
        pg8::gemm_phase<EpiBf16>(lds, Gemm{(const bf16_t*)(ws + WS_MEMN), (const bf16_t*)(ws + WS_WMKV), 1024, 1024, 1024, 128, 128},
            Sched{2, 4, opaque_s(G), (opaque_s(bx) + 64) % opaque_s(G), 0, BIG, 0u, 256u * 1024 * 2, 0u, 0u, 256u * 1024 * 2, 0u}, EpiBf16{(bf16_t*)(ws + WS_KMEM), 1024, 0, 1.0f, nullptr, 0});
        pg8::gemm_phase<EpiBf16>(lds, Gemm{(const bf16_t*)(ws + WS_WMKV) + (size_t)1024 * 1024, (const bf16_t*)(ws + WS_MEMN), 1024, 1024, 1024, 128, 128},
            Sched{4, 2, opaque_s(G), (opaque_s(bx) + 128) % opaque_s(G), 0, BIG, 0u, 256u * 1024 * 2, 0u, 0u, 256u * 1024 * 2, 0u}, EpiBf16{(bf16_t*)(ws + WS_VTMEM), 512, 0, 1.0f, nullptr, 0});
        }
#endif
        GSYNC();
#ifndef NO_POST
        postproj_phase(pp, l);
#endif
        GSYNC();
#ifndef NO_G1
        for (int r_ = 0; r_ < opaque_s(GREP); ++r_) {
        pg8::gemm_phase<EpiBf16>(lds, Gemm{XC, (const bf16_t*)(ws + WS_WLRU), 1024, 128, 128, 128, 128},
            Sched{64, 8, opaque_s(G), opaque_s(bx), 0, BIG, 0u, 256u * 1024 * 2, 128u * 2, 0u, 256u * 128 * 2, 0u}, EpiBf16{(bf16_t*)(ws + WS_RI), 2048, 0, 1.0f, nullptr, 0});
        pg8::gemm_phase<EpiBf16>(lds, Gemm{PROJ, (const bf16_t*)(ws + WS_WC1), 16 * LDP, 2048, 2048, LDP * 2, 128},
            Sched{32, 1, opaque_s(G), (opaque_s(bx) + 32) % opaque_s(G), 1, BIG, 0u, 0u, 0u, 0u, 0u, 0u}, EpiBf16{(bf16_t*)(ws + WS_HID), 256, 2, 1.0f, (const float*)(ws + WS_CBIAS), 0});
        pg8::gemm_phase<EpiBf16>(lds, Gemm{PROJ, (const bf16_t*)(ws + WS_KMEM), LDP, 1024, 256, 128, 128},
            Sched{64, 4, opaque_s(G), opaque_s(bx), 0, 32, (unsigned)C_QM * 2, 256u * LDP * 2, 256u * 2, 0u, 256u * 2, 256u * 1024 * 2}, EpiBf16{H, 1024, 0, 0.0625f * LOG2E, nullptr, 0});
        }
#endif
        GSYNC();
#ifndef NO_SCAN
        scan_phase(pp, l, 0);
#if defined(DUP_SCAN0)
        scan_phase(pp, l, 0);
#endif
#endif
#ifndef NO_MSM
        memsoftmax_phase(pp);
#endif
#ifndef NO_G2
        for (int r_ = 0; r_ < opaque_s(GREP); ++r_) {
        pg8::gemm_phase<EpiF32>(lds, Gemm{(const bf16_t*)(ws + WS_HID), (const bf16_t*)(ws + WS_WC2), 256, 256, 256, 128, 128},
            Sched{32, 1, opaque_s(G), (opaque_s(bx) + 96) % opaque_s(G), 0, 16, 0u, 256u * 256 * 2, 0u, 0u, 0u, 256u * 256 * 2}, EpiF32{(float*)(ws + WS_CRAW), 64, 64});
        }
#endif
        GSYNC();
#ifndef NO_SCAN
        scan_phase(pp, l, 1);
#endif
#ifndef NO_CMPF
        cmpfinal_phase(pp);
#endif
#ifndef NO_G1
        for (int r_ = 0; r_ < opaque_s(GREP); ++r_) {
        pg8::gemm_phase<EpiBf16>(lds, Gemm{H, (const bf16_t*)(ws + WS_VTMEM), 1024, 512, 256, 128, 128},
            Sched{64, 4, opaque_s(G), opaque_s(bx), 0, 32, 0u, 256u * 1024 * 2, 256u * 2, 0u, 256u * 512 * 2, 256u * 2}, EpiBf16{PROJ, LDP, 0, 1.0f, nullptr, C_QM});
        }
#endif
        GSYNC();
#ifndef NO_ATT
#if defined(DUP_ATT)
        attn_phase(pp, lds, opaque_s(0) != 0);
        __syncthreads();
#endif
        attn_phase(pp, lds, true);
#endif
        GSYNC();
#ifndef NO_G3
        for (int r_ = 0; r_ < opaque_s(GREP); ++r_) {
        pg8::gemm_phase<EpiMerge>(lds, Gemm{XC, (const bf16_t*)(ws + WS_WBRA), 1024, 1024, 1024, 128, 128},
            Sched{64, 4, opaque_s(G), opaque_s(bx), 0, BIG, 0u, 256u * 1024 * 2, 0u, 0u, 256u * 1024 * 2, 0u}, EpiMerge{PROJ + C_GM, LDP, Y, H, 0});
        pg8::gemm_phase<EpiMerge>(lds, Gemm{PROJ + C_Q, (const bf16_t*)(ws + WS_WBRB), LDP, 1024, 1024, 128, 128},
            Sched{64, 4, opaque_s(G), opaque_s(bx), 0, BIG, 0u, 256u * LDP * 2, 0u, 0u, 256u * 1024 * 2, 0u}, EpiMerge{PROJ + C_GM + 1024, LDP, Y, H, 1});
        pg8::gemm_phase<EpiMerge>(lds, Gemm{PROJ + C_QM, (const bf16_t*)(ws + WS_WBRC), LDP, 1024, 1024, 128, 128},
            Sched{64, 4, opaque_s(G), opaque_s(bx), 0, BIG, 0u, 256u * LDP * 2, 0u, 0u, 256u * 1024 * 2, 0u}, EpiMerge{PROJ + C_GM + 2048, LDP, Y, H, 2});
        }
#endif
        GSYNC();
#ifndef NO_G2
        for (int r_ = 0; r_ < opaque_s(GREP); ++r_) {
        pg8::gemm_phase<EpiF32>(lds, Gemm{H, (const bf16_t*)(ws + WS_WOUT), 1024, 1024, 1024, 128, 128},
            Sched{64, 4, opaque_s(G), opaque_s(bx), 0, BIG, 0u, 256u * 1024 * 2, 0u, 0u, 256u * 1024 * 2, 0u}, EpiF32{Y, 1024, 1024});
        }
#endif
        GSYNC();
#ifndef NO_ROW
        row_phase((l == 0) ? pp->x : pp->out, Y, pp->ln_mix_post + (size_t)l * 1024, pp->out, pp->ln_mlp_pre + (size_t)l * 1024, H);
#endif
        GSYNC();
#ifndef NO_G1
        for (int r_ = 0; r_ < opaque_s(GREP); ++r_) {
        pg8::gemm_phase<EpiBf16>(lds, Gemm{H, (const bf16_t*)(ws + WS_WM1), 1024, 1024, 1024, 128, 128},
            Sched{64, 16, opaque_s(G), opaque_s(bx), 0, BIG, 0u, 256u * 1024 * 2, 0u, 0u, 256u * 1024 * 2, 0u}, EpiBf16{PROJ, FF_, 1, 1.0f, nullptr, 0});
        }
#endif
        GSYNC();
#ifndef NO_G2
        for (int r_ = 0; r_ < opaque_s(GREP); ++r_) {
        pg8::gemm_phase<EpiF32>(lds, Gemm{PROJ, (const bf16_t*)(ws + WS_WM2), FF_, FF_, FF_, 128, 128},
            Sched{64, 4, opaque_s(G), opaque_s(bx), 0, BIG, 0u, 256u * FF_ * 2, 0u, 0u, 256u * FF_ * 2, 0u}, EpiF32{Y, 1024, 1024});
        }
#endif
        GSYNC();
#ifndef NO_ROW
        row_phase(pp->out, Y, pp->ln_mlp_post + (size_t)l * 1024, pp->out, (l + 1 < NLAYER) ? pp->ln_mix_pre + (size_t)(l + 1) * 1024 : nullptr, (l + 1 < NLAYER) ? H : nullptr);
#endif
#ifndef NO_PREP
        if (l + 1 < NLAYER) prep_phase(pp, l + 1, lds);
#if defined(DUP_PREP)
        if (l + 1 < NLAYER) prep_phase(pp, l + 1, lds);
#endif
#endif
        GSYNC();
    }
#undef ws
#undef PROJ
#undef H
#undef XC
#undef Y
}

extern "C" void kernel_launch(void* const* d_in, const int* in_sizes, int n_in, void* d_out, int out_size, void* d_ws, size_t ws_size, hipStream_t stream) {
    static int grid = 0;
    if (grid == 0) {
        int dev = 0, cus = 0, per_cu = 0;
        hipGetDevice(&dev); hipDeviceGetAttribute(&cus, hipDeviceAttributeMultiprocessorCount, dev);
        hipFuncSetAttribute((const void*)fwd_megakernel, hipFuncAttributeMaxDynamicSharedMemorySize, LDS_BYTES);
        hipOccupancyMaxActiveBlocksPerMultiprocessor(&per_cu, (const void*)fwd_megakernel, 512, LDS_BYTES);
        if (per_cu < 1) per_cu = 1;
        (void)hipGetLastError();
        grid = cus * 1;
        if (ws_size < WS_END) { fprintf(stderr, "kernel_launch: workspace too small (%zu < %zu)\n", ws_size, (size_t)WS_END); grid = -1; }
    }
    if (grid < 0) return;
    Params p{};
    p.x = (const float*)d_in[0]; p.mem = (const float*)d_in[1]; p.pos = (const int*)d_in[2];
    p.ln_mix_pre = (const float*)d_in[3]; p.w_in = (const float*)d_in[4]; p.conv_w = (const float*)d_in[5]; p.conv_b = (const float*)d_in[6];
    p.lru_wr = (const float*)d_in[7]; p.lru_br = (const float*)d_in[8]; p.lru_wi = (const float*)d_in[9]; p.lru_bi = (const float*)d_in[10]; p.lru_lambda = (const float*)d_in[11];
    p.cmp_pe = (const float*)d_in[12]; p.cmp_w1 = (const float*)d_in[13]; p.cmp_b1 = (const float*)d_in[14]; p.cmp_w2 = (const float*)d_in[15];
    p.ln_mem = (const float*)d_in[16]; p.w_mem_kv = (const float*)d_in[17]; p.w_br_rnn = (const float*)d_in[18]; p.w_br_nsa = (const float*)d_in[19]; p.w_br_mem = (const float*)d_in[20]; p.w_out = (const float*)d_in[21];
    p.ln_mix_post = (const float*)d_in[22]; p.ln_mlp_pre = (const float*)d_in[23]; p.mlp_w1 = (const float*)d_in[24]; p.mlp_w2 = (const float*)d_in[25]; p.ln_mlp_post = (const float*)d_in[26];
    p.out = (float*)d_out; p.ws = (unsigned char*)d_ws;
    (void)hipMemsetAsync((unsigned char*)d_ws + WS_BAR, 0, 16384, stream);
    void* args[] = {&p};
    hipError_t e = hipLaunchCooperativeKernel((const void*)fwd_megakernel, dim3(grid), dim3(512), args, LDS_BYTES, stream);
    if (e != hipSuccess) fprintf(stderr, "cooperative launch failed: %s (grid %d)\n", hipGetErrorString(e), grid);
}
```

Baseline: 7.261 ms.

## Restructure selected-block attention into per-tile 16x16 fp8 MFMA with LDS-resident state

```diff
diff --git a/kernel.hip b/kernel.hip
--- a/kernel.hip
+++ b/kernel.hip
@@ -55,12 +55,12 @@
 constexpr size_t WS_KF = al256(WS_CBIAS + 512 * 4);
 constexpr size_t WS_BAR = WS_KF + (size_t)8 * 64 * S_ * 2;
 constexpr size_t WS_END = WS_BAR + 16384;
-constexpr int L_BARST = 147392;
+constexpr int L_BARST = 155584;
 
 #ifndef GREP
 #define GREP 1
 #endif
-constexpr int LDS_BYTES = 147456;
+constexpr int LDS_BYTES = 155648;
 
 DI unsigned f2bf(float f) { unsigned u = __builtin_bit_cast(unsigned, f); return (u + 0x7fffu + ((u >> 16) & 1u)) >> 16; }
 DI unsigned pk2(float lo, float hi) { f32x2 f = {lo, hi}; bf16x2v r = __builtin_convertvector(f, bf16x2v); return __builtin_bit_cast(unsigned, r); }
@@ -327,8 +327,12 @@
 
 DI void tr_item(const float* W, int ldw, int srccol, int valid, int k0, bf16_t* WT, int ldt, int drow0, LAS float* scr, int lane) {
     const int c32 = lane & 31;
-#pragma unroll 8
-    for (int i = 0; i < 32; ++i) { const int kk = 2 * i + (lane >> 5); float v = 0.f; if (c32 < valid) v = W[(size_t)(k0 + kk) * ldw + srccol + c32]; scr[kk * 33 + c32] = v; }
+    float vv[32];
+    const float* wp = W + (size_t)(k0 + (lane >> 5)) * ldw + srccol + (c32 < valid ? c32 : 0);
+#pragma unroll
+    for (int i = 0; i < 32; ++i) vv[i] = wp[(size_t)(2 * i) * ldw];
+#pragma unroll
+    for (int i = 0; i < 32; ++i) scr[(2 * i + (lane >> 5)) * 33 + c32] = (c32 < valid) ? vv[i] : 0.f;
     __builtin_amdgcn_s_waitcnt(0xc07f); asm volatile("s_waitcnt lgkmcnt(0)" ::: "memory");
     const int c = lane & 7;
 #pragma unroll
@@ -470,30 +474,26 @@
         u32x4 lo = *(const u32x4*)base, hi = *(const u32x4*)(base + 32);
         rope8(lo, hi, (float)pp->pos[t], d0, sc);
         *(u32x4*)base = lo; *(u32x4*)(base + 32) = hi; }
-    for (int i = gtid; i < 8 * 128 * 2 * 2 * 64; i += NT) { const int ln = i & 63, kp = (i >> 6) & 1, u = (i >> 7) & 1, j = (i >> 8) & 127, bg = i >> 15, b = bg >> 2, g = bg & 3;
-        const int n = ln & 31, hh = ln >> 5, t = 64 * j + 32 * u + n;
-        const float posf = (float)pp->pos[b * S_ + t];
+    for (int i = gtid; i < 8 * 128 * 4 * 64; i += NT) { const int ln = i & 63, sub = (i >> 6) & 3, j = (i >> 8) & 127, bg = i >> 15, b = bg >> 2, g = bg & 3;
+        const int r16 = ln & 15, quad = ln >> 4, t = 64 * j + 16 * sub + r16, dl = 8 * quad;
+        const bf16_t* base = PROJ + (size_t)(b * S_ + t) * LDP + C_KS + g * 64 + dl;
+        u32x4 lo = *(const u32x4*)base, hi = *(const u32x4*)(base + 32);
+        rope8(lo, hi, (float)pp->pos[b * S_ + t], dl, 1.0f);
         u32x4 outw;
-#pragma unroll
-        for (int q = 0; q < 2; ++q) { const int ks = 2 * kp + q, d0 = 16 * ks + 8 * hh, dl = d0 & 31;
-            const bf16_t* base = PROJ + (size_t)(b * S_ + t) * LDP + C_KS + g * 64 + dl;
-            u32x4 lo = *(const u32x4*)base, hi = *(const u32x4*)(base + 32);
-            rope8(lo, hi, posf, dl, 1.0f);
-            const u32x4 r = (d0 < 32) ? lo : hi;
-            const unsigned w0 = pk4_fp8(bflo(r.x), bfhi(r.x), bflo(r.y), bfhi(r.y)), w1 = pk4_fp8(bflo(r.z), bfhi(r.z), bflo(r.w), bfhi(r.w));
-            if (q == 0) { outw.x = w0; outw.y = w1; } else { outw.z = w0; outw.w = w1; } }
+        outw.x = pk4_fp8(bflo(lo.x), bfhi(lo.x), bflo(lo.y), bfhi(lo.y)); outw.y = pk4_fp8(bflo(lo.z), bfhi(lo.z), bflo(lo.w), bfhi(lo.w));
+        outw.z = pk4_fp8(bflo(hi.x), bfhi(hi.x), bflo(hi.y), bfhi(hi.y)); outw.w = pk4_fp8(bflo(hi.z), bfhi(hi.z), bflo(hi.w), bfhi(hi.w));
         *(u32x4*)((unsigned char*)(ws + WS_KF) + (size_t)i * 16) = outw; }
-    for (int i = gtid; i < 8 * 128 * 2 * 2 * 64; i += NT) { const int ln = i & 63, u = (i >> 6) & 1, ds = (i >> 7) & 1, j = (i >> 8) & 127, bg = i >> 15, b = bg >> 2, g = bg & 3;
-        const int n = ln & 31, hh = ln >> 5;
+    for (int i = gtid; i < 8 * 128 * 4 * 64; i += NT) { const int ln = i & 63, dsub = (i >> 6) & 3, j = (i >> 8) & 127, bg = i >> 15, b = bg >> 2, g = bg & 3;
+        const int r16 = ln & 15, quad = ln >> 4;
         u32x4 outw;
 #pragma unroll
-        for (int st = 0; st < 2; ++st) { const int key0 = 64 * j + 32 * u + 16 * st + 4 * hh;
-            const bf16_t* src = PROJ + (size_t)(b * S_ + key0) * LDP + C_VS + g * 64 + 32 * ds + n;
+        for (int kst = 0; kst < 2; ++kst) { const int key0 = 64 * j + 32 * kst + 4 * quad;
+            const bf16_t* src = PROJ + (size_t)(b * S_ + key0) * LDP + C_VS + g * 64 + 16 * dsub + r16;
             float v[8];
 #pragma unroll
-            for (int e = 0; e < 8; ++e) v[e] = bf2f(src[(size_t)(e < 4 ? e : e + 4) * LDP]);
+            for (int e = 0; e < 8; ++e) v[e] = bf2f(src[(size_t)(e < 4 ? e : e + 12) * LDP]);
             const unsigned w0 = pk4_fp8(v[0], v[1], v[2], v[3]), w1 = pk4_fp8(v[4], v[5], v[6], v[7]);
-            if (st == 0) { outw.x = w0; outw.y = w1; } else { outw.z = w0; outw.w = w1; } }
+            if (kst == 0) { outw.x = w0; outw.y = w1; } else { outw.z = w0; outw.w = w1; } }
         *(u32x4*)((unsigned char*)(ws + WS_VTS) + (size_t)i * 16) = outw; }
     for (int i = gtid; i < 2 * 4 * 1024 * 64; i += NT) { const int d = i & 63, t8 = (i >> 6) & 1023, g = (i >> 16) & 3, b = (i >> 18) & 1, which = 1;
         const bf16_t* src = PROJ + (size_t)(b * S_ + t8 * 8) * LDP + (which ? C_VW : C_VS) + g * 64 + d;
@@ -611,7 +611,7 @@
 }
 
 constexpr int KSTR = 144, VSTR = 136;
-constexpr int L_K = 0, L_V = 2 * 64 * KSTR, L_IMP = L_V + 2 * 64 * VSTR, IMPSTR = 132, L_SEL = L_IMP + 64 * IMPSTR * 4, L_ATT_END = L_SEL + 64 * 16, L_OT = L_ATT_END;
+constexpr int L_K = 0, L_V = 2 * 64 * KSTR, L_IMP = L_V + 2 * 64 * VSTR, IMPSTR = 132, L_SEL = L_IMP + 64 * IMPSTR * 4, L_ATT_END = L_SEL + 64 * 16, L_OT = L_ATT_END, L_Q8 = L_OT + 65536, L_ML = L_Q8 + 16384, OSSTR = 272;
 DI int crow(int r, int hi) { return (r & 3) + 8 * (r >> 2) + 4 * hi; }
 
 struct TileSrc { const bf16_t* K; int kstr; const bf16_t* Vt; int vstr; };
@@ -728,89 +728,79 @@
     __syncthreads();
 }
 
-DI void sel_direct(const unsigned char* __restrict__ KFb, const unsigned char* __restrict__ VFb, u64 uLo, u64 uHi, const bf16x8 (&qf)[4], f32x16 (&o)[2], float& m_run, float& l_run,
-                   int tl, int tb, u64 selLo, u64 selHi, int lane) {
-    const int hh = lane >> 5;
+typedef float f32x4v __attribute__((ext_vector_type(4)));
+DI void sel_tile(const u32x4 (&kc)[4], const u32x4 (&vf)[4], int j, LAS unsigned char* OSw, const LAS unsigned char* Q8w, LAS float* MLw, u64 tmLo, u64 tmHi, int tb, int wave, int lane) {
+    const int q = lane & 15, quad = lane >> 4, head = q & 3, slot = q >> 2;
     const float NEGINF = -__builtin_inff();
+    const bool tbit = (((j < 64 ? tmLo : tmHi) >> (j & 63)) & 1ull) != 0ull && lane < 8;
+    unsigned act = (unsigned)__ballot(tbit) & 0xffu;
+    while (act != 0u) {
+        const int t0 = __builtin_ctz(act); act &= act - 1u;
+        int t1 = -1, t2 = -1, t3 = -1;
+        if (act != 0u) { t1 = __builtin_ctz(act); act &= act - 1u; }
+        if (act != 0u) { t2 = __builtin_ctz(act); act &= act - 1u; }
+        if (act != 0u) { t3 = __builtin_ctz(act); act &= act - 1u; }
+        const int tsel = slot == 0 ? t0 : (slot == 1 ? t1 : (slot == 2 ? t2 : t3));
+        const bool valid = tsel >= 0; const int tk = valid ? tsel : t0; const int rho = 4 * tk + head;
+        const long qa = *(const LAS long*)(Q8w + rho * 64 + 8 * quad), qb = *(const LAS long*)(Q8w + rho * 64 + 32 + 8 * quad);
+        f32x4v s[4];
+#pragma unroll
+        for (int sub = 0; sub < 4; ++sub) { s[sub] = (f32x4v){0.f, 0.f, 0.f, 0.f};
+            s[sub] = __builtin_amdgcn_mfma_f32_16x16x32_fp8_fp8(mk64(kc[sub].x, kc[sub].y), qa, s[sub], 0, 0, 0);
+            s[sub] = __builtin_amdgcn_mfma_f32_16x16x32_fp8_fp8(mk64(kc[sub].z, kc[sub].w), qb, s[sub], 0, 0, 0); }
+        if (j == tb) { const int tlk = 8 * wave + tk;
+#pragma unroll
+            for (int sub = 0; sub < 4; ++sub)
+#pragma unroll
+                for (int i = 0; i < 4; ++i) { const int kk = 16 * sub + 4 * quad + i; if (kk > tlk) s[sub][i] = NEGINF; } }
+        float mloc = fmaxf(fmaxf(s[0][0], s[1][0]), fmaxf(s[2][0], s[3][0]));
+#pragma unroll
+        for (int i = 1; i < 4; ++i) mloc = fmaxf(mloc, fmaxf(fmaxf(s[0][i], s[1][i]), fmaxf(s[2][i], s[3][i])));
+        mloc = fmaxf(mloc, shx(mloc, 16, lane)); mloc = fmaxf(mloc, shx(mloc, 32, lane));
+        const float m_old = MLw[rho], l_old = MLw[32 + rho];
+        const float mnew = fmaxf(m_old, mloc);
+        const float msafe = (mnew == NEGINF) ? 0.f : mnew;
+        const float alpha = fexp2(m_old - msafe);
+        const float sb = valid ? msafe - 8.0f : __builtin_inff();
+        float ls = 0.f;
+#pragma unroll
+        for (int sub = 0; sub < 4; ++sub)
+#pragma unroll
+            for (int i = 0; i < 4; ++i) { s[sub][i] = fexp2(s[sub][i] - sb); ls += s[sub][i]; }
+        ls += shx(ls, 16, lane); ls += shx(ls, 32, lane);
+        if (valid && quad == 0) { MLw[rho] = mnew; MLw[32 + rho] = l_old * alpha + ls; }
+        const long pb0 = mk64(pk4_fp8(s[0][0], s[0][1], s[0][2], s[0][3]), pk4_fp8(s[1][0], s[1][1], s[1][2], s[1][3]));
+        const long pb1 = mk64(pk4_fp8(s[2][0], s[2][1], s[2][2], s[2][3]), pk4_fp8(s[3][0], s[3][1], s[3][2], s[3][3]));
+#pragma unroll
+        for (int dsub = 0; dsub < 4; ++dsub) { LAS f32x4v* op = (LAS f32x4v*)(OSw + rho * OSSTR + (16 * dsub + 4 * quad) * 4);
+            f32x4v oacc = *op * alpha;
+            oacc = __builtin_amdgcn_mfma_f32_16x16x32_fp8_fp8(mk64(vf[dsub].x, vf[dsub].y), pb0, oacc, 0, 0, 0);
+            oacc = __builtin_amdgcn_mfma_f32_16x16x32_fp8_fp8(mk64(vf[dsub].z, vf[dsub].w), pb1, oacc, 0, 0, 0);
+            if (valid) *op = oacc; }
+    }
+}
+DI int sg_pop(u64& uLo, u64& uHi) {
+    int j = -1;
+    if (uLo != 0ull) { j = __builtin_ctzll(uLo); uLo &= uLo - 1ull; } else if (uHi != 0ull) { j = 64 + __builtin_ctzll(uHi); uHi &= uHi - 1ull; }
+    return j;
+}
+DI void sel_gather(const unsigned char* __restrict__ KFb, const unsigned char* __restrict__ VFb, u64 uLo, u64 uHi, LAS unsigned char* OSw, const LAS unsigned char* Q8w, LAS float* MLw,
+                   u64 tmLo, u64 tmHi, int tb, int wave, int lane) {
     const unsigned char* kp = KFb + lane * 16;
     const unsigned char* vp = VFb + lane * 16;
-    long q8[4];
-#pragma unroll
-    for (int ks = 0; ks < 4; ++ks) { const u32x4 w = __builtin_bit_cast(u32x4, qf[ks]);
-        q8[ks] = mk64(pk4_fp8(bflo(w.x), bfhi(w.x), bflo(w.y), bfhi(w.y)), pk4_fp8(bflo(w.z), bfhi(w.z), bflo(w.w), bfhi(w.w))); }
-    u32x4 kc[2][2], kn[2][2];
-    int j = (uLo != 0ull) ? __builtin_ctzll(uLo) : 64 + __builtin_ctzll(uHi);
-    if (uLo != 0ull) uLo &= uLo - 1ull; else uHi &= uHi - 1ull;
-#pragma unroll
-    for (int u = 0; u < 2; ++u)
-#pragma unroll
-        for (int p = 0; p < 2; ++p) kc[u][p] = *(const u32x4*)(kp + (size_t)(((j * 2 + u) * 2 + p) * 1024));
+    u32x4 kb0[4], kb1[4], kb2[4], kb3[4], vb0[4], vb1[4], vb2[4], vb3[4];
+#define SG_LOAD(KB, VB, jj) do { _Pragma("unroll") for (int sub = 0; sub < 4; ++sub) { KB[sub] = *(const u32x4*)(kp + (size_t)(((jj) * 4 + sub) * 1024)); VB[sub] = *(const u32x4*)(vp + (size_t)(((jj) * 4 + sub) * 1024)); } } while (0)
+#define SG_STEP(KC, VC, KL, VL) { const int j3 = sg_pop(uLo, uHi); { const int j3c = j3 < 0 ? 0 : j3; SG_LOAD(KL, VL, j3c); } sel_tile(KC, VC, j0, OSw, Q8w, MLw, tmLo, tmHi, tb, wave, lane); if (j1 < 0) break; j0 = j1; j1 = j2; j2 = j3; }
+    int j0 = sg_pop(uLo, uHi), j1 = sg_pop(uLo, uHi), j2 = sg_pop(uLo, uHi);
+    SG_LOAD(kb0, vb0, j0); { const int j1c = j1 < 0 ? 0 : j1, j2c = j2 < 0 ? 0 : j2; SG_LOAD(kb1, vb1, j1c); SG_LOAD(kb2, vb2, j2c); }
     for (;;) {
-        const bool more = (uLo | uHi) != 0ull;
-        int jn = j;
-        if (more) { jn = (uLo != 0ull) ? __builtin_ctzll(uLo) : 64 + __builtin_ctzll(uHi); if (uLo != 0ull) uLo &= uLo - 1ull; else uHi &= uHi - 1ull;
-#pragma unroll
-            for (int u = 0; u < 2; ++u)
-#pragma unroll
-                for (int p = 0; p < 2; ++p) kn[u][p] = *(const u32x4*)(kp + (size_t)(((jn * 2 + u) * 2 + p) * 1024)); }
-        u32x4 vf[2][2];
-#pragma unroll
-        for (int ds = 0; ds < 2; ++ds)
-#pragma unroll
-            for (int u = 0; u < 2; ++u) vf[ds][u] = *(const u32x4*)(vp + (size_t)(((j * 2 + ds) * 2 + u) * 1024));
-        f32x16 s[2];
-#pragma unroll
-        for (int u = 0; u < 2; ++u) {
-#pragma unroll
-            for (int e = 0; e < 16; ++e) s[u][e] = 0.f;
-#pragma unroll
-            for (int p = 0; p < 2; ++p) {
-                s[u] = __builtin_amdgcn_mfma_f32_32x32x16_fp8_fp8(mk64(kc[u][p].x, kc[u][p].y), q8[2 * p], s[u], 0, 0, 0);
-                s[u] = __builtin_amdgcn_mfma_f32_32x32x16_fp8_fp8(mk64(kc[u][p].z, kc[u][p].w), q8[2 * p + 1], s[u], 0, 0, 0); }
-        }
-        const bool bit = ((j < 64 ? selLo : selHi) >> (j & 63)) & 1ull;
-        if (j == tb) {
-#pragma unroll
-            for (int u = 0; u < 2; ++u)
-#pragma unroll
-                for (int e = 0; e < 16; ++e) { const int kk = 32 * u + crow(e, hh); if (kk > tl) s[u][e] = NEGINF; }
-        }
-        float mloc = fmaxf(s[0][0], s[1][0]);
-#pragma unroll
-        for (int e = 1; e < 16; ++e) mloc = fmaxf(mloc, fmaxf(s[0][e], s[1][e]));
-        mloc = fmaxf(mloc, shx(mloc, 32, lane));
-        const float mnew = bit ? fmaxf(m_run, mloc) : m_run;
-        const float msafe = (mnew == NEGINF) ? 0.f : mnew;
-        const float alpha = fexp2(m_run - msafe);
-        const float sub = bit ? msafe - 8.0f : __builtin_inff();
-        float ls = 0.f;
-#pragma unroll
-        for (int u = 0; u < 2; ++u)
-#pragma unroll
-            for (int e = 0; e < 16; ++e) { s[u][e] = fexp2(s[u][e] - sub); ls += s[u][e]; }
-        l_run = l_run * alpha + ls; m_run = mnew;
-        if (__ballot(alpha != 1.0f) != 0ull) {
-#pragma unroll
-            for (int ds = 0; ds < 2; ++ds)
-#pragma unroll
-                for (int e = 0; e < 16; ++e) o[ds][e] *= alpha;
-        }
-#pragma unroll
-        for (int u = 0; u < 2; ++u)
-#pragma unroll
-            for (int st = 0; st < 2; ++st) {
-                const long pb = mk64(pk4_fp8(s[u][8 * st], s[u][8 * st + 1], s[u][8 * st + 2], s[u][8 * st + 3]), pk4_fp8(s[u][8 * st + 4], s[u][8 * st + 5], s[u][8 * st + 6], s[u][8 * st + 7]));
-#pragma unroll
-                for (int ds = 0; ds < 2; ++ds) { const long av = st == 0 ? mk64(vf[ds][u].x, vf[ds][u].y) : mk64(vf[ds][u].z, vf[ds][u].w);
-                    o[ds] = __builtin_amdgcn_mfma_f32_32x32x16_fp8_fp8(av, pb, o[ds], 0, 0, 0); }
-            }
-        if (!more) break;
-#pragma unroll
-        for (int u = 0; u < 2; ++u)
-#pragma unroll
-            for (int p = 0; p < 2; ++p) kc[u][p] = kn[u][p];
-        j = jn;
-    }
+        SG_STEP(kb0, vb0, kb3, vb3)
+        SG_STEP(kb1, vb1, kb0, vb0)
+        SG_STEP(kb2, vb2, kb1, vb1)
+        SG_STEP(kb3, vb3, kb2, vb2)
+    }
+#undef SG_LOAD
+#undef SG_STEP
 }
 
 DI void attn_phase(PP pp, LAS unsigned char* lds, bool do_store) {
@@ -823,9 +813,10 @@
     unsigned char* ws = pp->ws; bf16_t* PROJ = (bf16_t*)(ws + WS_PROJ);
     const int n = lane & 31, hh = lane >> 5, G = G_;
     for (int it = 0; it < 4; ++it) {
-        const int cc = (it & 1) ? (G - 1 - bx_) : bx_;
-        const int rho = it * G + cc; if (rho >= 1024) continue;
-        const int tb = 127 - (rho >> 3), bg = rho & 7, b = bg >> 2, g = bg & 3;
+        int tb, bg;
+        if (G == 256) { const int kx = bx_ >> 3; bg = bx_ & 7; tb = 127 - (it * 32 + ((it & 1) ? 31 - kx : kx)); }
+        else { const int cc = (it & 1) ? (G - 1 - bx_) : bx_; const int rho = it * G + cc; if (rho >= 1024) continue; tb = 127 - (rho >> 3); bg = rho & 7; }
+        const int b = bg >> 2, g = bg & 3;
         const int t0 = 64 * tb, tl = 8 * wave + (n >> 2), r = n & 3, t = t0 + tl;
         const size_t trow = (size_t)b * S_ + t;
         bf16_t* qptr = PROJ + trow * LDP + C_Q + (4 * g + r) * 64;
@@ -880,30 +871,6 @@
             if (prt == 0) { LAS unsigned* sm = (LAS unsigned*)(lds + L_SEL) + tok * 4; sm[0] = mk[0]; sm[1] = mk[1]; sm[2] = mk[2]; sm[3] = mk[3]; }
             __syncthreads();
         }
-        u64 selLo, selHi;
-        { const LAS unsigned* sm = (const LAS unsigned*)(lds + L_SEL) + tl * 4; selLo = (u64)sm[0] | ((u64)sm[1] << 32); selHi = (u64)sm[2] | ((u64)sm[3] << 32); }
-        {
-            TileSrc src{PROJ + (size_t)b * S_ * LDP + C_KS + g * 64, LDP, (const bf16_t*)(ws + WS_VTS) + (size_t)bg * 64 * S_, S_};
-            float m = -__builtin_inff(), l = 0.f;
-#pragma unroll
-            for (int ds = 0; ds < 2; ++ds)
-#pragma unroll
-                for (int e = 0; e < 16; ++e) o[ds][e] = 0.f;
-            u64 uLo = 0ull, uHi = 0ull;
-            { const LAS unsigned* sm = (const LAS unsigned*)(lds + L_SEL) + 8 * wave * 4;
-#pragma unroll
-              for (int i = 0; i < 8; ++i) { uLo |= (u64)sm[4 * i] | ((u64)sm[4 * i + 1] << 32); uHi |= (u64)sm[4 * i + 2] | ((u64)sm[4 * i + 3] << 32); } }
-            uLo = ((u64)(unsigned)__builtin_amdgcn_readfirstlane((int)(unsigned)(uLo >> 32)) << 32) | (unsigned)__builtin_amdgcn_readfirstlane((int)(unsigned)uLo);
-            uHi = ((u64)(unsigned)__builtin_amdgcn_readfirstlane((int)(unsigned)(uHi >> 32)) << 32) | (unsigned)__builtin_amdgcn_readfirstlane((int)(unsigned)uHi);
-            sel_direct((const unsigned char*)(ws + WS_KF) + (size_t)bg * 128 * 4096, (const unsigned char*)(ws + WS_VTS) + (size_t)bg * 128 * 4096, uLo, uHi, qf, o, m, l, tl, tb, selLo, selHi, lane);
-            __syncthreads();
-            l += shx(l, 32, lane);
-            const float f = sigmoidf_(bf2f(PROJ[((size_t)b * S_ + t) * LDP + C_GN + g * 12 + r * 3 + 1])) / (sigmoidf_(bf2f(PROJ[((size_t)b * S_ + t) * LDP + C_GN + g * 12 + r * 3])) * fmaxf(l, 1e-30f));
-#pragma unroll
-            for (int ds = 0; ds < 2; ++ds)
-#pragma unroll
-                for (int e = 0; e < 16; ++e) OT[(ds * 16 + e) * 64] += f * o[ds][e];
-        }
         {
             TileSrc src{PROJ + (size_t)b * S_ * LDP + C_KW + g * 64, LDP, (const bf16_t*)(ws + WS_VTW) + (size_t)bg * 64 * S_, S_};
             float m = -__builtin_inff(), l = 0.f;
@@ -918,19 +885,43 @@
             for (int ds = 0; ds < 2; ++ds)
 #pragma unroll
                 for (int e = 0; e < 16; ++e) OT[(ds * 16 + e) * 64] += f * o[ds][e];
+        }
+        __syncthreads();
+        {
+            u64 uLo = 0ull, uHi = 0ull;
+            { const LAS unsigned* sm = (const LAS unsigned*)(lds + L_SEL) + 8 * wave * 4;
+#pragma unroll
+              for (int i = 0; i < 8; ++i) { uLo |= (u64)sm[4 * i] | ((u64)sm[4 * i + 1] << 32); uHi |= (u64)sm[4 * i + 2] | ((u64)sm[4 * i + 3] << 32); } }
+            uLo = ((u64)(unsigned)__builtin_amdgcn_readfirstlane((int)(unsigned)(uLo >> 32)) << 32) | (unsigned)__builtin_amdgcn_readfirstlane((int)(unsigned)uLo);
+            uHi = ((u64)(unsigned)__builtin_amdgcn_readfirstlane((int)(unsigned)(uHi >> 32)) << 32) | (unsigned)__builtin_amdgcn_readfirstlane((int)(unsigned)uHi);
+            u64 tmLo, tmHi;
+            { const LAS unsigned* sm = (const LAS unsigned*)(lds + L_SEL) + (8 * wave + (lane & 7)) * 4; tmLo = (u64)sm[0] | ((u64)sm[1] << 32); tmHi = (u64)sm[2] | ((u64)sm[3] << 32); }
+            LAS unsigned char* OSw = lds + wave * (32 * OSSTR); LAS unsigned char* Q8w = lds + L_Q8 + wave * 2048; LAS float* MLw = (LAS float*)(lds + L_ML) + wave * 64;
+            for (int i = lane; i < 32 * OSSTR / 4; i += 64) ((LAS float*)OSw)[i] = 0.f;
+            MLw[lane] = (lane < 32) ? -__builtin_inff() : 0.f;
+#pragma unroll
+            for (int ks = 0; ks < 4; ++ks) { const u32x4 w = __builtin_bit_cast(u32x4, qf[ks]);
+                *(LAS long*)(Q8w + n * 64 + 16 * ks + 8 * hh) = mk64(pk4_fp8(bflo(w.x), bfhi(w.x), bflo(w.y), bfhi(w.y)), pk4_fp8(bflo(w.z), bfhi(w.z), bflo(w.w), bfhi(w.w))); }
+            sel_gather((const unsigned char*)(ws + WS_KF) + (size_t)bg * 128 * 4096, (const unsigned char*)(ws + WS_VTS) + (size_t)bg * 128 * 4096, uLo, uHi, OSw, Q8w, MLw, tmLo, tmHi, tb, wave, lane);
         }
         if (do_store) {
             int ln2 = lane; asm volatile("" : "+v"(ln2));
             const int n2 = ln2 & 31, h2 = ln2 >> 5, t2 = t0 + 8 * wave + (n2 >> 2), r2 = n2 & 3;
             bf16_t* rowp = PROJ + ((size_t)b * S_ + t2) * LDP;
             const float gcv = sigmoidf_(bf2f(rowp[C_GN + g * 12 + r2 * 3]));
+            const LAS float* MLw = (const LAS float*)(lds + L_ML) + wave * 64;
+            const float fsel = sigmoidf_(bf2f(rowp[C_GN + g * 12 + r2 * 3 + 1])) / fmaxf(MLw[32 + n2], 1e-30f);
+            const LAS unsigned char* OSr = lds + wave * (32 * OSSTR) + n2 * OSSTR;
             bf16_t* op = rowp + C_Q + (4 * g + r2) * 64 + 4 * h2;
 #pragma unroll
             for (int ds = 0; ds < 2; ++ds)
 #pragma unroll
-                for (int gi = 0; gi < 4; ++gi) { const float* dummy = nullptr; (void)dummy; u32x2 w; w.x = pk2(gcv * OT[(ds * 16 + 4 * gi) * 64], gcv * OT[(ds * 16 + 4 * gi + 1) * 64]); w.y = pk2(gcv * OT[(ds * 16 + 4 * gi + 2) * 64], gcv * OT[(ds * 16 + 4 * gi + 3) * 64]);
+                for (int gi = 0; gi < 4; ++gi) { const f32x4v os = *(const LAS f32x4v*)(OSr + (32 * ds + 8 * gi + 4 * h2) * 4);
+                    u32x2 w; w.x = pk2(gcv * OT[(ds * 16 + 4 * gi) * 64] + fsel * os[0], gcv * OT[(ds * 16 + 4 * gi + 1) * 64] + fsel * os[1]);
+                    w.y = pk2(gcv * OT[(ds * 16 + 4 * gi + 2) * 64] + fsel * os[2], gcv * OT[(ds * 16 + 4 * gi + 3) * 64] + fsel * os[3]);
                     *(u32x2*)(op + 32 * ds + 8 * gi) = w; }
         }
+        __syncthreads();
     }
 }
 
@@ -969,7 +960,7 @@
         pg8::gemm_phase<EpiBf16>(lds, Gemm{(const bf16_t*)(ws + WS_MEMN), (const bf16_t*)(ws + WS_WMKV), 1024, 1024, 1024, 128, 128},
             Sched{2, 4, opaque_s(G), (opaque_s(bx) + 64) % opaque_s(G), 0, BIG, 0u, 256u * 1024 * 2, 0u, 0u, 256u * 1024 * 2, 0u}, EpiBf16{(bf16_t*)(ws + WS_KMEM), 1024, 0, 1.0f, nullptr, 0});
         pg8::gemm_phase<EpiBf16>(lds, Gemm{(const bf16_t*)(ws + WS_WMKV) + (size_t)1024 * 1024, (const bf16_t*)(ws + WS_MEMN), 1024, 1024, 1024, 128, 128},
-            Sched{4, 2, opaque_s(G), (opaque_s(bx) + 128) % opaque_s(G), 0, BIG, 0u, 256u * 1024 * 2, 0u, 0u, 256u * 1024 * 2, 0u}, EpiBf16{(bf16_t*)(ws + WS_VTMEM), 512, 0, 1.0f, nullptr, 0});
+            Sched{4, 2, opaque_s(G), (opaque_s(bx) + 48) % opaque_s(G), 0, BIG, 0u, 256u * 1024 * 2, 0u, 0u, 256u * 1024 * 2, 0u}, EpiBf16{(bf16_t*)(ws + WS_VTMEM), 512, 0, 1.0f, nullptr, 0});
         }
 #endif
         GSYNC();
```

Result: faster. 6.999 ms (-3.6%).
